# Kernel tuning notes

Measured on AMD Instinct MI355X. Metric: run time of the kernel, lower is better.

Reference implementation:

```python
"""Hybrid bidirectional encoder trunk (Hymba-style parallel head groups).

Each layer: RMSNorm -> one combined input projection whose columns are split
between two head groups that read the same normalised input:
  group A: 2-D neighbourhood attention over the (ROWS x GRID_W) token grid,
           min(8, ROWS) x 16 clamped window, keys/values gathered per query row,
           learned per-head relative-position bias over the 2-D offset;
  group B: sliding-window grouped-query attention (|t - s| <= 128) with ALiBi
           distance penalty and a learned per-head sink logit, banded blocks;
-> per-group RMSNorm -> concat -> one output projection -> residual add.
Then RMSNorm -> gated MLP with a centred width-3 depthwise convolution between
the up-projection and the SiLU gate -> residual add. Final RMSNorm.

Inputs:  x_prompt (BATCH, SEQ, D_MODEL), x_sample (DEC_BATCH, DEC_SEQ, D_MODEL)
Outputs: y_prompt (BATCH, SEQ, D_MODEL), y_sample (DEC_BATCH, DEC_SEQ, D_MODEL)
"""
import math
import jax, jax.numpy as jnp
from jax import lax
import numpy as np

D_MODEL = 1024
BATCH = 1
SEQ = 16384
DEPTH = 2
DEC_BATCH = 2
DEC_SEQ = 16384

HEAD_DIM = 64
H_A = 8
D_A = H_A * HEAD_DIM
H_B = 8
H_KV = 2
GROUP = H_B // H_KV
D_B = H_B * HEAD_DIM
D_KV = H_KV * HEAD_DIM
D_MIX = D_A + D_B
W_IN_COLS = 3 * D_A + D_B + 2 * D_KV
GRID_W = 64
KH_MAX = 8
KW = 16
WINDOW = 128
BLOCK = 128
D_FF = 2816
CONV_W = 3
EPS = 1e-6


def rmsnorm(x, g):
    xf = x.astype(jnp.float32)
    inv = lax.rsqrt(jnp.mean(xf * xf, axis=-1, keepdims=True) + EPS)
    return (xf * inv).astype(x.dtype) * g


def neighbourhood_attention(q, k, v, rpb):
    B, T = q.shape[0], q.shape[1]
    rows = T // GRID_W
    kh = min(KH_MAX, rows)
    scale = 1.0 / math.sqrt(HEAD_DIM)
    q = q.reshape(B, rows, GRID_W, H_A, HEAD_DIM)
    k = k.reshape(B, rows, GRID_W, H_A, HEAD_DIM)
    v = v.reshape(B, rows, GRID_W, H_A, HEAD_DIM)
    cols = np.arange(GRID_W)
    col_start = np.clip(cols - KW // 2, 0, GRID_W - KW)
    col_idx = col_start[:, None] + np.arange(KW)
    dc = jnp.asarray(col_idx - cols[:, None] + (KW - 1))

    def row_step(r):
        rs = jnp.clip(r - kh // 2, 0, rows - kh)
        q_r = lax.dynamic_index_in_dim(q, r, axis=1, keepdims=False)
        k_w = lax.dynamic_slice_in_dim(k, rs, kh, axis=1)[:, :, col_idx]
        v_w = lax.dynamic_slice_in_dim(v, rs, kh, axis=1)[:, :, col_idx]
        dr = rs + jnp.arange(kh) - r + (KH_MAX - 1)
        bias = rpb[:, dr[:, None, None], dc[None]]
        bias = bias.transpose(0, 2, 1, 3).astype(jnp.float32)
        s = jnp.einsum('bqhd,brqwhd->bhqrw', q_r, k_w).astype(jnp.float32) * scale + bias[None]
        p = jax.nn.softmax(s.reshape(B, H_A, GRID_W, kh * KW), axis=-1)
        p = p.reshape(B, H_A, GRID_W, kh, KW).astype(v.dtype)
        return jnp.einsum('bhqrw,brqwhd->bqhd', p, v_w)

    out = lax.map(row_step, jnp.arange(rows))
    return out.transpose(1, 0, 2, 3, 4).reshape(B, T, D_A)


def sliding_window_attention(q, k, v, sinks):
    B, T = q.shape[0], q.shape[1]
    nb = T // BLOCK
    scale = 1.0 / math.sqrt(HEAD_DIM)
    slopes = jnp.exp2(-8.0 * jnp.arange(1, H_B + 1, dtype=jnp.float32) / H_B)
    slope = slopes.reshape(H_KV, GROUP)[None, :, :, None, None]
    sink = sinks.astype(jnp.float32).reshape(H_KV, GROUP)[None, :, :, None]
    q = q.reshape(B, nb, BLOCK, H_KV, GROUP, HEAD_DIM)
    pad = ((0, 0), (BLOCK, BLOCK), (0, 0), (0, 0))
    kp = jnp.pad(k, pad)
    vp = jnp.pad(v, pad)

    def block_step(i):
        q_i = lax.dynamic_index_in_dim(q, i, axis=1, keepdims=False)
        k_i = lax.dynamic_slice_in_dim(kp, i * BLOCK, 3 * BLOCK, axis=1)
        v_i = lax.dynamic_slice_in_dim(vp, i * BLOCK, 3 * BLOCK, axis=1)
        t = i * BLOCK + jnp.arange(BLOCK)
        s_pos = (i - 1) * BLOCK + jnp.arange(3 * BLOCK)
        dist = jnp.abs(t[:, None] - s_pos[None, :])
        valid = (dist <= WINDOW) & (s_pos >= 0)[None, :] & (s_pos < T)[None, :]
        logits = jnp.einsum('bqkgd,bskd->bkgqs', q_i, k_i).astype(jnp.float32) * scale
        logits = logits - slope * dist.astype(jnp.float32)
        logits = jnp.where(valid, logits, -jnp.inf)
        m = jnp.maximum(jnp.max(logits, axis=-1), sink)
        e = jnp.exp(logits - m[..., None])
        denom = jnp.sum(e, axis=-1) + jnp.exp(sink - m)
        p = (e / denom[..., None]).astype(v.dtype)
        return jnp.einsum('bkgqs,bskd->bqkgd', p, v_i).reshape(B, BLOCK, D_B)

    out = lax.map(block_step, jnp.arange(nb))
    return out.transpose(1, 0, 2, 3).reshape(B, T, D_B)


def dwconv3(u, w, b):
    up = jnp.pad(u, ((0, 0), (1, 1), (0, 0)))
    return up[:, :-2] * w[0] + up[:, 1:-1] * w[1] + up[:, 2:] * w[2] + b


def trunk(x, norm_mix, w_in, rpb, sinks, norm_grp, w_out, norm_ffn, w_up, conv_w, conv_b, w_down, norm_final):
    B, T = x.shape[0], x.shape[1]
    for l in range(DEPTH):
        h = rmsnorm(x, norm_mix[l])
        proj = h @ w_in[l]
        o = 0
        qa = proj[..., o:o + D_A].reshape(B, T, H_A, HEAD_DIM); o += D_A
        ka = proj[..., o:o + D_A].reshape(B, T, H_A, HEAD_DIM); o += D_A
        va = proj[..., o:o + D_A].reshape(B, T, H_A, HEAD_DIM); o += D_A
        qb = proj[..., o:o + D_B].reshape(B, T, H_B, HEAD_DIM); o += D_B
        kb = proj[..., o:o + D_KV].reshape(B, T, H_KV, HEAD_DIM); o += D_KV
        vb = proj[..., o:o + D_KV].reshape(B, T, H_KV, HEAD_DIM)
        out_a = neighbourhood_attention(qa, ka, va, rpb[l])
        out_b = sliding_window_attention(qb, kb, vb, sinks[l])
        out_a = rmsnorm(out_a, norm_grp[l, :D_A])
        out_b = rmsnorm(out_b, norm_grp[l, D_A:])
        x = x + jnp.concatenate([out_a, out_b], axis=-1) @ w_out[l]
        h = rmsnorm(x, norm_ffn[l])
        u = dwconv3(h @ w_up[l], conv_w[l], conv_b[l])
        gate, val = u[..., :D_FF], u[..., D_FF:]
        x = x + (jax.nn.silu(gate) * val) @ w_down[l]
    return rmsnorm(x, norm_final)


def setup_inputs(seed: int = 0) -> dict:
    key = jax.random.key(seed)
    ks = jax.random.split(key, 16)
    f32 = jnp.float32
    nrm = lambda k, shape, s: jax.random.normal(k, shape, f32) * s
    return {
        "x_prompt": nrm(ks[0], (BATCH, SEQ, D_MODEL), 1.0),
        "x_sample": nrm(ks[1], (DEC_BATCH, DEC_SEQ, D_MODEL), 1.0),
        "norm_mix": 1.0 + nrm(ks[2], (DEPTH, D_MODEL), 0.02),
        "w_in": nrm(ks[3], (DEPTH, D_MODEL, W_IN_COLS), D_MODEL ** -0.5),
        "rpb": nrm(ks[4], (DEPTH, H_A, 2 * KH_MAX - 1, 2 * KW - 1), 0.5),
        "sinks": nrm(ks[5], (DEPTH, H_B), 0.5),
        "norm_grp": 1.0 + nrm(ks[6], (DEPTH, D_MIX), 0.02),
        "w_out": nrm(ks[7], (DEPTH, D_MIX, D_MODEL), D_MIX ** -0.5),
        "norm_ffn": 1.0 + nrm(ks[8], (DEPTH, D_MODEL), 0.02),
        "w_up": nrm(ks[9], (DEPTH, D_MODEL, 2 * D_FF), D_MODEL ** -0.5),
        "conv_w": nrm(ks[10], (DEPTH, CONV_W, 2 * D_FF), CONV_W ** -0.5),
        "conv_b": nrm(ks[11], (DEPTH, 2 * D_FF), 0.02),
        "w_down": nrm(ks[12], (DEPTH, D_FF, D_MODEL), D_FF ** -0.5),
        "norm_final": 1.0 + nrm(ks[13], (D_MODEL,), 0.02),
    }


def reference(x_prompt, x_sample, norm_mix, w_in, rpb, sinks, norm_grp, w_out, norm_ffn, w_up, conv_w, conv_b, w_down, norm_final):
    y_prompt = trunk(x_prompt, norm_mix, w_in, rpb, sinks, norm_grp, w_out, norm_ffn, w_up, conv_w, conv_b, w_down, norm_final)
    y_sample = trunk(x_sample, norm_mix, w_in, rpb, sinks, norm_grp, w_out, norm_ffn, w_up, conv_w, conv_b, w_down, norm_final)
    return (y_prompt, y_sample)
```

## Files before the change

### kernel.hip

```cpp
#include <hip/hip_runtime.h>
#include <cstdio>
#include <cstdint>

#ifndef MK_N_LAUNCHES
#define MK_N_LAUNCHES 1
#endif

#ifndef REP_MASK
#define REP_MASK 0
#endif
#define LAS __attribute__((address_space(3)))
#define GAS __attribute__((address_space(1)))
typedef unsigned short bf16_t;
typedef short bf16x8 __attribute__((ext_vector_type(8)));
typedef short s16x4 __attribute__((ext_vector_type(4)));
typedef float f32x2 __attribute__((ext_vector_type(2)));
typedef float f32x4 __attribute__((ext_vector_type(4)));
typedef float f32x16 __attribute__((ext_vector_type(16)));
typedef unsigned u32x2 __attribute__((ext_vector_type(2)));
typedef unsigned u32x4 __attribute__((ext_vector_type(4)));
typedef __bf16 bf16x2_t __attribute__((ext_vector_type(2)));

constexpr int SEQ = 16384, NSEQ = 3, M = NSEQ * SEQ;
constexpr int D = 1024, NIN = 2304, DFF = 2816, NUP = 2 * DFF, DEPTH = 2;
constexpr int COL_QA = 0, COL_KA = 512, COL_VA = 1024, COL_QB = 1536, COL_KB = 2048, COL_VB = 2176;
constexpr float EPS = 1e-6f;
constexpr float LOG2E = 1.4426950408889634f;
constexpr float C2 = 0.125f * LOG2E;
constexpr int UPM = 252;
constexpr int MP = M + NSEQ - 1;
constexpr int UP_NM = (MP + UPM - 1) / UPM;

constexpr size_t MiB = 1u << 20;
constexpr size_t WS_CTL = 0, CTL_ZERO_BYTES = 64 * 1024;
constexpr size_t W_IN_B = (size_t)NIN * D * 2, W_OUT_B = (size_t)D * D * 2, W_UP_B = (size_t)NUP * D * 2, W_DN_B = (size_t)D * DFF * 2;
constexpr size_t WS_W = 1 * MiB, W_LAYER_B = W_IN_B + W_OUT_B + W_UP_B + W_DN_B;
constexpr size_t WS_XB = 48 * MiB + 4096;
constexpr size_t WS_SSX = 146 * MiB, WS_SSA = 149 * MiB;
constexpr size_t WS_PROJ = 152 * MiB;
constexpr size_t WS_ATT = 368 * MiB;
constexpr size_t WS_HID = 152 * MiB;
constexpr size_t WS_END = 464 * MiB;
static_assert(WS_W + DEPTH * W_LAYER_B <= 48 * MiB && WS_XB + (size_t)(MP + 300) * D * 2 <= WS_SSX && WS_SSX + (size_t)M * 64 <= WS_SSA && WS_SSA + (size_t)M * 64 <= WS_PROJ, "ws map");
static_assert(WS_PROJ + (size_t)M * NIN * 2 <= WS_ATT && WS_ATT + (size_t)M * D * 2 <= WS_END && WS_HID + (size_t)M * DFF * 2 <= WS_END, "ws map");
constexpr int CW_BAR = 1024;

constexpr int RING_BYTES = 131072;
constexpr int MISC_OFF = RING_BYTES;
constexpr int TAB_OFF = RING_BYTES + 1024;
constexpr int TAB_BYTES = 20 * 1024;
constexpr int LDS_BYTES = TAB_OFF + TAB_BYTES;
constexpr int NWAVES = 8;

__device__ __forceinline__ unsigned cvtpk(float lo, float hi) { f32x2 v = {lo, hi}; bf16x2_t b = __builtin_convertvector(v, bf16x2_t); return __builtin_bit_cast(unsigned, b); }
__device__ __forceinline__ float wave_sum(float v) {
#pragma unroll
    for (int o = 1; o < 64; o <<= 1) v += __shfl_xor(v, o);
    return v;
}
__device__ __forceinline__ float dpp_shr1(float x) { return __int_as_float(__builtin_amdgcn_update_dpp(0, __float_as_int(x), 0x111, 0xf, 0xf, true)); }
__device__ __forceinline__ float dpp_shl1(float x) { return __int_as_float(__builtin_amdgcn_update_dpp(0, __float_as_int(x), 0x101, 0xf, 0xf, true)); }
__device__ __forceinline__ float swap_max(float v) { auto rr = __builtin_amdgcn_permlane32_swap(__float_as_uint(v), __float_as_uint(v), false, false); return fmaxf(__uint_as_float(rr[0]), __uint_as_float(rr[1])); }
__device__ __forceinline__ float swap_sum(float v) { auto rr = __builtin_amdgcn_permlane32_swap(__float_as_uint(v), __float_as_uint(v), false, false); return __uint_as_float(rr[0]) + __uint_as_float(rr[1]); }
#define LDS_WAIT() asm volatile("s_waitcnt lgkmcnt(0)" ::: "memory")
#define VM_WAIT() asm volatile("s_waitcnt vmcnt(0)" ::: "memory")

namespace pg8 {
constexpr int BM = 256, BK = 64, HALF = 128, HTB = HALF * BK * 2, NXCD = 8, WGM = 8;
__host__ __device__ __forceinline__ int lds_byte(int r, int c) { const int st = (r >> 4) * 2 + (c >> 5), rr = r & 15, cc = c & 31, ob = rr * 64 + cc * 2; return st * 1024 + (ob ^ (((ob >> 9) & 1) << 5)); }
__host__ __device__ __forceinline__ void stage_rc(int b, int& R, int& C) { const int st = b / 1024, sb = b % 1024, swz = sb ^ (((sb >> 9) & 1) << 5); R = (st >> 1) * 16 + swz / 64; C = (st & 1) * 32 + (swz % 64) / 2; }
__host__ __device__ __forceinline__ int perm32(int rho) { const int n = rho >> 4, i = rho & 15; return 8 * (i >> 2) + 4 * n + (i & 3); }

struct Unit { int pm, pn; };
struct Gemm { const char* A; const char* Bt; int K; long a_tstep, a_hstep, b_tstep, b_hstep; int amap; long a_pad; };

struct StaticOrder {
    int nM, nN, nwg, G, c;
    __device__ void init(int nM_, int nN_, int G_, int c_) { nM = nM_; nN = nN_; nwg = nM * nN; G = G_; c = c_; }
    __device__ bool next(int i, Unit& u) const {
        const long L = (long)i * G + c; if (L >= nwg) return false;
        int wgid = (int)L; { const int q = nwg / NXCD, r = nwg % NXCD, xcd = wgid % NXCD, off = wgid / NXCD; wgid = (xcd < r ? xcd * (q + 1) : r * (q + 1) + (xcd - r) * q) + off; }
        const int nig = WGM * nN, gid = wgid / nig, fm = gid * WGM, gsz = (nM - fm) < WGM ? (nM - fm) : WGM;
        u.pm = fm + ((wgid % nig) % gsz); u.pn = (wgid % nig) / gsz; return true;
    }
};

template <class Epi, bool ALIGN_EPI>
__device__ __forceinline__ void gemm_phase(LAS unsigned char* lds, const Gemm g, const StaticOrder& S, const Epi& E) {
    int tid_ = threadIdx.x; asm volatile("" : "+v"(tid_));
    const int tid = tid_, wid = __builtin_amdgcn_readfirstlane(tid >> 6), lane = tid & 63, wr = wid >> 2, wc = wid & 3, fr = lane & 15, fq = lane >> 4;
    const int K = g.K, nt = K / BK;
    unsigned voffA[2], voffB[2];
#pragma unroll
    for (int i = 0; i < 2; ++i) { int R, C; stage_rc(tid * 16 + i * 8192, R, C); const int Rb = (R & ~31) + perm32(R & 31);
        const int Ra = g.amap ? (126 * (R >> 6) + 8 * (R & 15) + ((R >> 4) & 3)) : R;
        voffA[i] = (unsigned)(Ra * K + C) * 2u; voffB[i] = (unsigned)(Rb * K + C) * 2u; }
    const size_t kstep = (size_t)(BK * 2);
    const size_t ahs = (size_t)g.a_hstep, bhs = (size_t)g.b_hstep;
    const unsigned ldsw = (unsigned)wid * 1024u;
    const int aoff = lds_byte(wr * 64 + fr, fq * 8), boff = lds_byte(wc * 32 + fr, fq * 8);
#define PG8_SA(b, h) (((b) * 2 + (h)) * HTB)
#define PG8_SB(b, h) ((4 + (b) * 2 + (h)) * HTB)
#define PG8_STAGE(bufoff, gbase, voff) do { _Pragma("unroll") for (int _i = 0; _i < 2; ++_i) \
        __builtin_amdgcn_global_load_lds((const unsigned*)((const char*)(gbase) + (voff)[_i]), (LAS unsigned*)(lds + (bufoff) + ldsw + _i * 8192), 16, 0, 0); } while (0)
#define PG8_LDA(dst, b, h) do { _Pragma("unroll") for (int m = 0; m < 4; ++m) _Pragma("unroll") for (int k = 0; k < 2; ++k) dst[m][k] = *(const LAS bf16x8*)(lds + PG8_SA(b, h) + aoff + m * 2048 + k * 1024); } while (0)
#define PG8_LDB(dst, b, h) do { _Pragma("unroll") for (int n = 0; n < 2; ++n) _Pragma("unroll") for (int k = 0; k < 2; ++k) dst[n][k] = *(const LAS bf16x8*)(lds + PG8_SB(b, h) + boff + n * 2048 + k * 1024); } while (0)
#define PG8_MMA(ai, bj, At, Bt) do { __builtin_amdgcn_s_setprio(1); _Pragma("unroll") for (int m = 0; m < 4; ++m) _Pragma("unroll") for (int n = 0; n < 2; ++n) _Pragma("unroll") for (int k = 0; k < 2; ++k) \
        acc[ai][bj][m][n] = __builtin_amdgcn_mfma_f32_16x16x32_bf16(Bt[n][k], At[m][k], acc[ai][bj][m][n], 0, 0, 0); __builtin_amdgcn_s_setprio(0); } while (0)
#define PG8_WAIT_V(n) asm volatile("s_waitcnt vmcnt(" #n ")" ::: "memory")
#define PG8_WAIT_L(n) asm volatile("s_waitcnt lgkmcnt(" #n ")" ::: "memory")
#define PG8_BAR __builtin_amdgcn_s_barrier()
#define PG8_SCHED __builtin_amdgcn_sched_barrier(0)
    Unit cur, nxt; int ui = 0;
    if (!S.next(0, cur)) return;
    f32x4 acc[2][2][4][2];
#pragma unroll
    for (int a = 0; a < 2; ++a)
#pragma unroll
        for (int b = 0; b < 2; ++b)
#pragma unroll
            for (int m = 0; m < 4; ++m)
#pragma unroll
                for (int n = 0; n < 2; ++n) acc[a][b][m][n] = (f32x4){0.f, 0.f, 0.f, 0.f};
    bf16x8 At[4][2], B0[2][2], B1[2][2];
    const char* cA = g.A + (size_t)cur.pm * g.a_tstep + (size_t)(cur.pm >> 6) * g.a_pad; const char* cB = g.Bt + (size_t)cur.pn * g.b_tstep;
    PG8_STAGE(PG8_SB(0, 0), cB, voffB); PG8_STAGE(PG8_SB(0, 1), cB + bhs, voffB); PG8_STAGE(PG8_SA(0, 0), cA, voffA); PG8_STAGE(PG8_SA(0, 1), cA + ahs, voffA);
    if (wr == 1) PG8_BAR;
    PG8_WAIT_V(2); PG8_BAR;
    PG8_STAGE(PG8_SB(1, 0), cB + kstep, voffB); PG8_STAGE(PG8_SA(1, 0), cA + kstep, voffA); PG8_STAGE(PG8_SB(1, 1), cB + bhs + kstep, voffB);
    PG8_WAIT_V(6); PG8_BAR;
    for (;;) {
        const bool has_next = S.next(ui + 1, nxt);
        const char* nA = has_next ? g.A + (size_t)nxt.pm * g.a_tstep + (size_t)(nxt.pm >> 6) * g.a_pad : cA; const char* nB = has_next ? g.Bt + (size_t)nxt.pn * g.b_tstep : cB;
        for (int th = 0; th < nt; th += (Epi::MIDK ? nt / 2 : nt)) {
        if constexpr (Epi::MIDK) { if (th) E.midk(acc, ui, wr, fr); }
        for (int t = th; t < th + (Epi::MIDK ? nt / 2 : nt); t += 2) {
            const bool last = (t == nt - 2);
            const char* a1 = cA + (size_t)(t + 1) * kstep;
            const char* a2 = last ? nA : cA + (size_t)(t + 2) * kstep; const char* b2 = last ? nB : cB + (size_t)(t + 2) * kstep;
            const char* a3 = a2 + kstep; const char* b3 = b2 + kstep;
            PG8_LDB(B0, 0, 0); PG8_LDB(B1, 0, 1); PG8_SCHED; PG8_LDA(At, 0, 0); PG8_STAGE(PG8_SA(1, 1), a1 + ahs, voffA);
            PG8_WAIT_V(8); PG8_WAIT_L(0); PG8_BAR; PG8_MMA(0, 0, At, B0); PG8_MMA(0, 1, At, B1); PG8_BAR; PG8_SCHED;
            PG8_LDA(At, 0, 1); PG8_STAGE(PG8_SB(0, 0), b2, voffB); PG8_STAGE(PG8_SB(0, 1), b2 + bhs, voffB); PG8_STAGE(PG8_SA(0, 0), a2, voffA);
            PG8_WAIT_V(8); PG8_WAIT_L(0); PG8_BAR; PG8_MMA(1, 0, At, B0); PG8_MMA(1, 1, At, B1); PG8_BAR; PG8_SCHED;
            PG8_LDB(B0, 1, 0); PG8_LDB(B1, 1, 1); PG8_SCHED; PG8_LDA(At, 1, 0); PG8_STAGE(PG8_SA(0, 1), a2 + ahs, voffA);
            PG8_WAIT_V(8); PG8_WAIT_L(0); PG8_BAR; PG8_MMA(0, 0, At, B0); PG8_MMA(0, 1, At, B1); PG8_BAR; PG8_SCHED;
            PG8_LDA(At, 1, 1); PG8_STAGE(PG8_SB(1, 0), b3, voffB); PG8_STAGE(PG8_SB(1, 1), b3 + bhs, voffB); PG8_STAGE(PG8_SA(1, 0), a3, voffA);
            PG8_WAIT_V(8); PG8_WAIT_L(0); PG8_BAR; PG8_MMA(1, 0, At, B0); PG8_MMA(1, 1, At, B1); PG8_BAR; PG8_SCHED;
        }
        }
        if constexpr (ALIGN_EPI) { if (wr == 0) PG8_BAR; }
        E(acc, cur, ui, wr, wc, fr, fq);
        if (!has_next) break;
#pragma unroll
        for (int a = 0; a < 2; ++a)
#pragma unroll
            for (int b = 0; b < 2; ++b)
#pragma unroll
                for (int m = 0; m < 4; ++m)
#pragma unroll
                    for (int n = 0; n < 2; ++n) acc[a][b][m][n] = (f32x4){0.f, 0.f, 0.f, 0.f};
        cur = nxt; cA = nA; cB = nB; ++ui;
        if constexpr (ALIGN_EPI) { if (wr == 1) PG8_BAR; }
    }
    PG8_WAIT_V(0);
    if constexpr (!ALIGN_EPI) { if (wr == 0) PG8_BAR; }
    PG8_BAR;
#undef PG8_SA
#undef PG8_SB
#undef PG8_STAGE
#undef PG8_LDA
#undef PG8_LDB
#undef PG8_MMA
#undef PG8_WAIT_V
#undef PG8_WAIT_L
#undef PG8_BAR
#undef PG8_SCHED
}

struct EpiProj {
    static constexpr bool MIDK = false;
    bf16_t* O; const LAS float* rs;
    __device__ __forceinline__ void operator()(const f32x4 (&acc)[2][2][4][2], const Unit& u, int ui, int wr, int wc, int fr, int fq) const {
        const float sct = (u.pn < 2 || u.pn == 6 || u.pn == 7) ? C2 : 1.0f;
        const LAS float* rsu = rs + ui * 256;
#pragma unroll
        for (int ai = 0; ai < 2; ++ai)
#pragma unroll
            for (int m = 0; m < 4; ++m) { const int row = ai * HALF + wr * 64 + m * 16 + fr; const float sc = rsu[row] * sct;
                bf16_t* rowp = O + (size_t)(u.pm * BM + row) * NIN + u.pn * BM + wc * 32 + 8 * fq;
#pragma unroll
                for (int bj = 0; bj < 2; ++bj) { const f32x4 v0 = acc[ai][bj][m][0] * sc, v1 = acc[ai][bj][m][1] * sc;
                    u32x4 w; w.x = cvtpk(v0[0], v0[1]); w.y = cvtpk(v0[2], v0[3]); w.z = cvtpk(v1[0], v1[1]); w.w = cvtpk(v1[2], v1[3]);
                    *(u32x4*)(rowp + bj * HALF) = w; } }
    }
};
__device__ __forceinline__ float bf_lo(unsigned w) { return __uint_as_float(w << 16); }
__device__ __forceinline__ float bf_hi(unsigned w) { return __uint_as_float(w & 0xffff0000u); }
template <bool GRP> struct EpiRes {
    static constexpr bool MIDK = GRP;
    bf16_t* xb; float* ssx; const LAS f32x2* rs2;
    __device__ __forceinline__ void midk(f32x4 (&acc)[2][2][4][2], int ui, int wr, int fr) const {
        const LAS f32x2* rsu = rs2 + ui * 256;
#pragma unroll
        for (int ai = 0; ai < 2; ++ai)
#pragma unroll
            for (int m = 0; m < 4; ++m) { const float ra = rsu[ai * HALF + wr * 64 + m * 16 + fr].x;
#pragma unroll
                for (int bj = 0; bj < 2; ++bj)
#pragma unroll
                    for (int n = 0; n < 2; ++n) acc[ai][bj][m][n] *= ra; }
    }
    __device__ __forceinline__ void operator()(const f32x4 (&acc)[2][2][4][2], const Unit& u, int ui, int wr, int wc, int fr, int fq) const {
        const int row0 = wr * 64 + fr, col0 = u.pn * BM + wc * 32 + 8 * fq;
        GAS bf16_t* xp = (GAS bf16_t*)xb + (size_t)(u.pm * BM + (u.pm >> 6) + row0) * D + col0;
        GAS float* sp = (GAS float*)ssx + (size_t)(u.pm * BM + row0) * 16 + u.pn * 4 + wc;
        const LAS f32x2* rsu = rs2 + ui * 256 + row0;
#pragma unroll
        for (int ai = 0; ai < 2; ++ai)
#pragma unroll
            for (int m = 0; m < 4; ++m) {
                float sc = 1.0f; if constexpr (GRP) sc = rsu[ai * HALF + m * 16].y;
                float ss = 0.f;
#pragma unroll
                for (int bj = 0; bj < 2; ++bj) {
                    const u32x4 rw = *(const GAS u32x4*)(xp + bj * HALF);
                    const f32x4 r0 = (f32x4){bf_lo(rw.x), bf_hi(rw.x), bf_lo(rw.y), bf_hi(rw.y)}, r1 = (f32x4){bf_lo(rw.z), bf_hi(rw.z), bf_lo(rw.w), bf_hi(rw.w)};
                    const f32x4 v0 = r0 + acc[ai][bj][m][0] * sc, v1 = r1 + acc[ai][bj][m][1] * sc;
                    u32x4 w; w.x = cvtpk(v0[0], v0[1]); w.y = cvtpk(v0[2], v0[3]); w.z = cvtpk(v1[0], v1[1]); w.w = cvtpk(v1[2], v1[3]);
                    *(GAS u32x4*)(xp + bj * HALF) = w;
                    ss += (v0[0] * v0[0] + v0[1] * v0[1]) + (v0[2] * v0[2] + v0[3] * v0[3]) + (v1[0] * v1[0] + v1[1] * v1[1]) + (v1[2] * v1[2] + v1[3] * v1[3]); }
                ss += __shfl_xor(ss, 16); ss += __shfl_xor(ss, 32);
                if (fq == 0) *sp = ss;
                const int adv = (m == 3) ? (HALF - 48) : 16;
                xp += (size_t)adv * D; sp += adv * 16;
                asm volatile("" : "+v"(xp), "+v"(sp));
                if (m & 1) asm volatile("" ::: "memory"); }
    }
};
struct EpiUp {
    static constexpr bool MIDK = false;
    bf16_t* hid; const float* cw; const float* cb; const LAS float* rs;
    __device__ __forceinline__ void operator()(const f32x4 (&acc)[2][2][4][2], const Unit& u, int ui, int wr, int wc, int fr, int fq) const {
        const LAS float* rsu = rs + ui * 256 + wr * 64 + fr;
        float inv[8];
#pragma unroll
        for (int q = 0; q < 8; ++q) inv[q] = rsu[(q >> 2) * HALF + (q & 3) * 16];
        const int p0 = UPM * u.pm - 1 + 126 * wr + 8 * fr;
        const int cg = u.pn * HALF + wc * 32 + 8 * fq;
#pragma unroll
        for (int n = 0; n < 2; ++n) {
            const int c0 = cg + 4 * n;
            const GAS float* wp = (const GAS float*)cw + c0; const GAS float* bp = (const GAS float*)cb + c0;
            asm volatile("" : "+v"(wp), "+v"(bp));
            const f32x4 w0g = *(const GAS f32x4*)(wp), w1g = *(const GAS f32x4*)(wp + NUP), w2g = *(const GAS f32x4*)(wp + 2 * NUP), bg = *(const GAS f32x4*)(bp);
            const f32x4 w0v = *(const GAS f32x4*)(wp + DFF), w1v = *(const GAS f32x4*)(wp + NUP + DFF), w2v = *(const GAS f32x4*)(wp + 2 * NUP + DFF), bv = *(const GAS f32x4*)(bp + DFF);
            unsigned pk[8][2];
#pragma unroll
            for (int ep = 0; ep < 2; ++ep) {
                float rr[2][8];
#pragma unroll
                for (int e2 = 0; e2 < 2; ++e2) { const int e = 2 * ep + e2;
                    float xg[8], xv[8];
#pragma unroll
                    for (int q = 0; q < 8; ++q) { xg[q] = acc[q >> 2][0][q & 3][n][e] * inv[q]; xv[q] = acc[q >> 2][1][q & 3][n][e] * inv[q]; }
                    const float ug0 = dpp_shr1(xg[7]), uv0 = dpp_shr1(xv[7]), dg7 = dpp_shl1(xg[0]), dv7 = dpp_shl1(xv[0]);
#pragma unroll
                    for (int q = 0; q < 8; ++q) {
                        const float ug = q ? xg[q ? q - 1 : 0] : ug0, uv = q ? xv[q ? q - 1 : 0] : uv0, dg = (q < 7) ? xg[q < 7 ? q + 1 : 7] : dg7, dv = (q < 7) ? xv[q < 7 ? q + 1 : 7] : dv7;
                        const float gc = __builtin_fmaf(w0g[e], ug, __builtin_fmaf(w1g[e], xg[q], __builtin_fmaf(w2g[e], dg, bg[e])));
                        const float vc = __builtin_fmaf(w0v[e], uv, __builtin_fmaf(w1v[e], xv[q], __builtin_fmaf(w2v[e], dv, bv[e])));
                        const float sg = gc * __builtin_amdgcn_rcpf(1.0f + __builtin_amdgcn_exp2f(-LOG2E * gc));
                        rr[e2][q] = sg * vc; }
                }
#pragma unroll
                for (int q = 0; q < 8; ++q) pk[q][ep] = cvtpk(rr[0][q], rr[1][q]);
                __builtin_amdgcn_sched_barrier(0);
            }
#pragma unroll
            for (int q = 0; q < 8; ++q) { const int j = 8 * fr + q; int p = p0 + q; asm volatile("" : "+v"(p));
                const int tok = p - (p > SEQ ? 1 : 0) - (p > 2 * SEQ + 1 ? 1 : 0);
                if (j >= 1 && j <= 126 && p < MP && p != SEQ && p != 2 * SEQ + 1) { u32x2 w; w.x = pk[q][0]; w.y = pk[q][1]; *(GAS u32x2*)((GAS bf16_t*)hid + (size_t)tok * DFF + c0) = w; } }
            __builtin_amdgcn_sched_barrier(0);
        }
    }
};
}

namespace att {
constexpr int PITCH = NIN * 2;
template <int MODE>
__device__ __forceinline__ void wave_unit(LAS unsigned char* wl, const bf16_t* proj, bf16_t* attn, float* ssa,
                                          int qtok0, int qcol, int kcol, int vcol, int ktok0, int ntiles,
                                          const LAS float* rpbh, int dr0, float slope2, float sink2, int outcol, int sscol, int lane) {
    const int r32 = lane & 31, hi = lane >> 5;
    LAS unsigned char* Ks = wl; LAS unsigned char* Vs = wl + 8192;
    const char* kg = (const char*)(proj + (size_t)ktok0 * NIN + kcol) + (size_t)lane * PITCH;
    const char* vg = (const char*)(proj + (size_t)ktok0 * NIN + vcol) + (size_t)(lane >> 2) * PITCH + (lane & 3) * 16;
#define DMA_K(t) do { _Pragma("unroll") for (int c_ = 0; c_ < 8; ++c_) __builtin_amdgcn_global_load_lds((const unsigned*)(kg + (size_t)(t) * 64 * PITCH + c_ * 16), (LAS unsigned*)(Ks + c_ * 1024), 16, 0, 0); } while (0)
#define DMA_V(t) do { _Pragma("unroll") for (int p_ = 0; p_ < 8; ++p_) __builtin_amdgcn_global_load_lds((const unsigned*)(vg + (size_t)(t) * 64 * PITCH + (size_t)(p_ & 3) * 16 * PITCH + (p_ >> 2) * 64), (LAS unsigned*)(Vs + p_ * 1024), 16, 0, 0); } while (0)
    DMA_K(0); DMA_V(0);
    bf16x8 qr[2][4];
#pragma unroll
    for (int sub = 0; sub < 2; ++sub)
#pragma unroll
        for (int d0 = 0; d0 < 4; ++d0) qr[sub][d0] = *(const bf16x8*)(proj + (size_t)(qtok0 + 32 * sub + r32) * NIN + qcol + 16 * d0 + 8 * hi);
    f32x16 o[2][2];
#pragma unroll
    for (int a = 0; a < 2; ++a)
#pragma unroll
        for (int b = 0; b < 2; ++b)
#pragma unroll
            for (int r = 0; r < 16; ++r) o[a][b][r] = 0.f;
    float mrun[2], lrun[2];
    mrun[0] = mrun[1] = (MODE == 1) ? sink2 : -1e30f;
    lrun[0] = lrun[1] = (MODE == 1 && hi == 0) ? 1.0f : 0.0f;
    const LAS unsigned char* kp = Ks + hi * 1024 + r32 * 16;
    const LAS unsigned char* vp = Vs + ((lane >> 4) & 1) * 32 + (lane & 3) * 8 + (4 * hi + ((lane & 15) >> 2)) * 64;
    const float NEG = -INFINITY;
    for (int t = 0; t < ntiles; ++t) {
        const bool more = (t + 1 < ntiles);
        asm volatile("s_waitcnt vmcnt(8)" ::: "memory");
#pragma unroll
        for (int sub = 0; sub < 2; ++sub) {
            f32x16 p0, p1;
#pragma unroll
            for (int r = 0; r < 16; ++r) { p0[r] = 0.f; p1[r] = 0.f; }
            {
            bf16x8 kf[8];
#pragma unroll
            for (int d0 = 0; d0 < 4; ++d0) { kf[2 * d0] = *(const LAS bf16x8*)(kp + d0 * 2048); kf[2 * d0 + 1] = *(const LAS bf16x8*)(kp + d0 * 2048 + 512); }
            if (sub == 1) { LDS_WAIT(); if (more) DMA_K(t + 1); }
#pragma unroll
            for (int d0 = 0; d0 < 4; ++d0) { p0 = __builtin_amdgcn_mfma_f32_32x32x16_bf16(kf[2 * d0], qr[sub][d0], p0, 0, 0, 0); p1 = __builtin_amdgcn_mfma_f32_32x32x16_bf16(kf[2 * d0 + 1], qr[sub][d0], p1, 0, 0, 0); }
            }
            if (MODE == 0) {
                const int c = 32 * sub + r32; const int cs = min(max(c - 8, 0), 48);
                const LAS float* bl = rpbh + (dr0 + t) * 32 + (15 - c + 4 * hi);
                const int rel = 4 * hi - cs;
#pragma unroll
                for (int r = 0; r < 16; ++r) { const int ko = (r & 3) + 8 * (r >> 2);
                    const float b0 = bl[ko], b1 = bl[ko + 32];
                    p0[r] = ((unsigned)(rel + ko) < 16u) ? p0[r] + b0 : NEG;
                    p1[r] = ((unsigned)(rel + ko + 32) < 16u) ? p1[r] + b1 : NEG; }
            } else {
                const float dq = (float)((qtok0 + 32 * sub + r32) - (ktok0 + 64 * t) - 4 * hi);
#pragma unroll
                for (int r = 0; r < 16; ++r) { const int ko = (r & 3) + 8 * (r >> 2);
                    const float d0_ = __builtin_fabsf(dq - (float)ko), d1_ = __builtin_fabsf(dq - (float)(ko + 32));
                    p0[r] = (d0_ <= 128.f) ? p0[r] - slope2 * d0_ : NEG;
                    p1[r] = (d1_ <= 128.f) ? p1[r] - slope2 * d1_ : NEG; }
            }
            float tm = fmaxf(p0[0], p1[0]);
#pragma unroll
            for (int r = 1; r < 16; ++r) tm = fmaxf(tm, fmaxf(p0[r], p1[r]));
            tm = swap_max(tm);
            const float mn = fmaxf(mrun[sub], tm);
            const float alpha = __builtin_amdgcn_exp2f(mrun[sub] - mn);
            mrun[sub] = mn;
            float rsum = 0.f;
#pragma unroll
            for (int r = 0; r < 16; ++r) { p0[r] = __builtin_amdgcn_exp2f(p0[r] - mn); p1[r] = __builtin_amdgcn_exp2f(p1[r] - mn); rsum += p0[r] + p1[r]; }
            lrun[sub] = lrun[sub] * alpha + rsum;
#pragma unroll
            for (int d0 = 0; d0 < 2; ++d0)
#pragma unroll
                for (int r = 0; r < 16; ++r) o[sub][d0][r] *= alpha;
            u32x4 pw[4];
#pragma unroll
            for (int i = 0; i < 4; ++i) { pw[0][i] = cvtpk(p0[2 * i], p0[2 * i + 1]); pw[1][i] = cvtpk(p0[8 + 2 * i], p0[8 + 2 * i + 1]); pw[2][i] = cvtpk(p1[2 * i], p1[2 * i + 1]); pw[3][i] = cvtpk(p1[8 + 2 * i], p1[8 + 2 * i + 1]); }
            if (sub == 0) asm volatile("s_waitcnt vmcnt(0)" ::: "memory");
#pragma unroll
            for (int d0 = 0; d0 < 2; ++d0)
#pragma unroll
                for (int ks = 0; ks < 4; ++ks) {
                    const s16x4 lo = __builtin_bit_cast(s16x4, __builtin_amdgcn_ds_read_tr16_b64_v4i16((LAS s16x4*)(vp + d0 * 4096 + ks * 1024)));
                    const s16x4 hh = __builtin_bit_cast(s16x4, __builtin_amdgcn_ds_read_tr16_b64_v4i16((LAS s16x4*)(vp + d0 * 4096 + ks * 1024 + 512)));
                    const bf16x8 vf = (bf16x8){lo[0], lo[1], lo[2], lo[3], hh[0], hh[1], hh[2], hh[3]};
                    o[sub][d0] = __builtin_amdgcn_mfma_f32_32x32x16_bf16(vf, __builtin_bit_cast(bf16x8, pw[ks]), o[sub][d0], 0, 0, 0); }
        }
        LDS_WAIT();
        if (more) DMA_V(t + 1);
    }
#undef DMA_K
#undef DMA_V
#pragma unroll
    for (int sub = 0; sub < 2; ++sub) {
        const float lt = swap_sum(lrun[sub]); const float il = 1.0f / lt;
        const int tok = qtok0 + 32 * sub + r32;
        float ss = 0.f;
#pragma unroll
        for (int d0 = 0; d0 < 2; ++d0)
#pragma unroll
            for (int g4 = 0; g4 < 4; ++g4) { const float a = o[sub][d0][4 * g4] * il, b = o[sub][d0][4 * g4 + 1] * il, c = o[sub][d0][4 * g4 + 2] * il, d = o[sub][d0][4 * g4 + 3] * il;
                ss += (a * a + b * b) + (c * c + d * d);
                u32x2 w; w.x = cvtpk(a, b); w.y = cvtpk(c, d);
                *(u32x2*)(attn + (size_t)tok * D + outcol + 32 * d0 + 8 * g4 + 4 * hi) = w; }
        ss = swap_sum(ss);
        if (hi == 0) ssa[(size_t)tok * 16 + sscol] = ss;
    }
}
}

#define XB_TMO      128
#define XB_XCNT(j)  (256  + 64 * (j))
#define XB_XSUB(j)  (1280 + 64 * (j))
#define XB_XGEN(j)  (2304 + 64 * (j))
#define XB_TOP      3328
#define XB_TOPGEN   3392
#define XCD_BAR_WORDS 3456
#define XB_SPIN_CAP (1u << 20)
__device__ __forceinline__ unsigned xb_ld(unsigned* p)              { return __hip_atomic_load(p, __ATOMIC_RELAXED, __HIP_MEMORY_SCOPE_AGENT); }
__device__ __forceinline__ unsigned xb_add(unsigned* p, unsigned v) { return __hip_atomic_fetch_add(p, v, __ATOMIC_RELAXED, __HIP_MEMORY_SCOPE_AGENT); }
__device__ __forceinline__ unsigned xb_xcc_id() { return (unsigned)__builtin_amdgcn_s_getreg((3 << 11) | 20) & 0xFu; }
#define XB_SPIN(cond, bar) do { unsigned _sp = 0; while (cond) { __builtin_amdgcn_s_sleep(1); \
    if ((++_sp & 255u) == 0u) { if (xb_ld(&(bar)[XB_TMO])) break; if (_sp > XB_SPIN_CAP) { atomicAdd(&(bar)[XB_TMO], 1u); break; } } } } while (0)
struct XcdBarrier { unsigned* bar; unsigned x; volatile LAS unsigned* st; };
__device__ __forceinline__ XcdBarrier xcd_barrier_post(unsigned* bar, volatile LAS unsigned* st) {
    XcdBarrier b; b.bar = bar; b.x = xb_xcc_id(); b.st = st;
    if (threadIdx.x == 0) (void)xb_add(&bar[XB_XCNT(b.x)], 1u);
    return b;
}
__device__ __forceinline__ void xcd_barrier_complete(unsigned* bar, unsigned x, unsigned& nloc, unsigned& nx) {
    const unsigned G = gridDim.x * gridDim.y * gridDim.z;
    unsigned sum, cnt, mine, sp = 0u;
    for (;;) {
        sum = 0u; cnt = 0u; mine = 0u;
#pragma unroll
        for (unsigned j = 0; j < 16; ++j) { const unsigned c = xb_ld(&bar[XB_XCNT(j)]); sum += c; cnt += (c > 0u) ? 1u : 0u; mine = (j == x) ? c : mine; }
        if (sum == G) break;
        __builtin_amdgcn_s_sleep(1);
        if ((++sp & 255u) == 0u) { if (xb_ld(&bar[XB_TMO])) break; if (sp > XB_SPIN_CAP) { atomicAdd(&bar[XB_TMO], 1u); break; } }
    }
    nloc = mine > 0u ? mine : 1u; nx = cnt > 0u ? cnt : 1u;
}
__device__ __forceinline__ void xcd_barrier(const XcdBarrier& b) {
    asm volatile("s_waitcnt vmcnt(0)" ::: "memory");
    __syncthreads();
    if (threadIdx.x == 0) {
        unsigned* bar = b.bar;
        __builtin_amdgcn_s_waitcnt(0);
        unsigned nloc = b.st[0], nx = b.st[1];
        if (nloc == 0u) { xcd_barrier_complete(bar, b.x, nloc, nx); b.st[0] = nloc; b.st[1] = nx; }
        const unsigned old = xb_add(&bar[XB_XSUB(b.x)], 1u);
        const unsigned gen = old / nloc;
        if (old + 1u == (gen + 1u) * nloc) {
            __builtin_amdgcn_fence(__ATOMIC_RELEASE, "agent");
            asm volatile("s_waitcnt vmcnt(0)" ::: "memory");
            const unsigned og = xb_add(&bar[XB_TOP], 1u);
            const unsigned tg = og / nx;
            if (og + 1u == (tg + 1u) * nx) xb_add(&bar[XB_TOPGEN], 1u);
            else XB_SPIN(xb_ld(&bar[XB_TOPGEN]) == tg, bar);
            __builtin_amdgcn_fence(__ATOMIC_ACQUIRE, "agent");
            xb_add(&bar[XB_XGEN(b.x)], 1u);
            asm volatile("s_waitcnt vmcnt(0)" ::: "memory");
        } else {
            XB_SPIN(xb_ld(&bar[XB_XGEN(b.x)]) == gen, bar);
            __builtin_amdgcn_fence(__ATOMIC_ACQUIRE, "agent");
            asm volatile("s_waitcnt vmcnt(0)" ::: "memory");
        }
    }
    __syncthreads();
}

struct Args { const float* in[14]; float* out; unsigned char* ws; int ph_lo, ph_hi, li, pad; };
constexpr int N_PHASES = 2 + 5 * DEPTH;

__device__ __forceinline__ void transpose_item(const float* W, const float* gain, int K, int N, bf16_t* WT, LAS float* scr, int item, int lane) {
    const int nblk = N / 32, kb = item / nblk, nb = item % nblk, k0 = 64 * kb, n0 = 32 * nb;
#pragma unroll 8
    for (int i = 0; i < 32; ++i) { const int kk = 2 * i + (lane >> 5); const float gk = gain ? gain[k0 + kk] : 1.0f; scr[kk * 33 + (lane & 31)] = W[(size_t)(k0 + kk) * N + n0 + (lane & 31)] * gk; }
    LDS_WAIT(); asm volatile("" ::: "memory");
    const int c = lane & 7;
#pragma unroll
    for (int j = 0; j < 4; ++j) { const int n = (lane >> 3) + 8 * j; const LAS float* s = scr + (8 * c) * 33 + n;
        u32x4 o; o.x = cvtpk(s[0 * 33], s[1 * 33]); o.y = cvtpk(s[2 * 33], s[3 * 33]); o.z = cvtpk(s[4 * 33], s[5 * 33]); o.w = cvtpk(s[6 * 33], s[7 * 33]);
        *(u32x4*)(WT + (size_t)(n0 + n) * K + k0 + 8 * c) = o; }
    LDS_WAIT(); asm volatile("" ::: "memory");
}

__global__ void __launch_bounds__(NWAVES * 64, 2) fwd_kernel(Args args) {
    extern __shared__ __attribute__((aligned(16))) unsigned char lds_raw[];
    LAS unsigned char* lds = (LAS unsigned char*)lds_raw;
    volatile LAS unsigned* MISC = (volatile LAS unsigned*)(lds + MISC_OFF);
    const int G = gridDim.x; const int bx = blockIdx.x; const int vcu = (G % 8 == 0) ? (bx % 8) * (G / 8) + bx / 8 : bx;
    unsigned char* ws = args.ws;
    unsigned* ctl = (unsigned*)(ws + WS_CTL);
    const float* x_p = args.in[0]; const float* x_s = args.in[1];
    const float* norm_mix = args.in[2]; const float* w_in = args.in[3]; const float* rpb = args.in[4]; const float* sinks = args.in[5];
    const float* norm_grp = args.in[6]; const float* w_out = args.in[7]; const float* norm_ffn = args.in[8]; const float* w_up = args.in[9];
    const float* conv_w = args.in[10]; const float* conv_b = args.in[11]; const float* w_down = args.in[12]; const float* norm_final = args.in[13];
    float* out = args.out;
    bf16_t* XB = (bf16_t*)(ws + WS_XB); float* SSX = (float*)(ws + WS_SSX); float* SSA = (float*)(ws + WS_SSA);
    bf16_t* PROJ = (bf16_t*)(ws + WS_PROJ); bf16_t* ATT = (bf16_t*)(ws + WS_ATT); bf16_t* HID = (bf16_t*)(ws + WS_HID);

    for (int u = threadIdx.x; u < 256; u += NWAVES * 64) ((LAS unsigned*)(lds + MISC_OFF))[u] = 0u;
    __syncthreads();
    XcdBarrier bar; bar.bar = ctl + CW_BAR; bar.x = 0; bar.st = nullptr;
    if (MK_N_LAUNCHES == 1) bar = xcd_barrier_post(ctl + CW_BAR, MISC + 8);
    const int lo = args.ph_lo, hi_ph = args.ph_hi;
#define PHASE_IDS int tid_ = threadIdx.x; asm volatile("" : "+v"(tid_)); const int tid = tid_, lane = tid & 63, wave = __builtin_amdgcn_readfirstlane(tid >> 6); const int gw = vcu * NWAVES + wave, NGW = G * NWAVES; (void)lane; (void)gw; (void)NGW
#ifndef PH_MASK
#define PH_MASK 0x7f
#endif
#define KIND(k) ((k) == 0 ? 0 : ((k) == N_PHASES - 1 ? 6 : 1 + ((k) - 1) % 5))
#define IN(k) (((PH_MASK >> KIND(k)) & 1) && lo <= (k) && (k) < hi_ph)
#define SEAM(k) do { if (IN(k) && IN((k) + 1)) xcd_barrier(bar); } while (0)

    if (IN(0)) {
        PHASE_IDS;
        LAS float* scr = (LAS float*)(lds + wave * 16384);
        constexpr int I_IN = (D / 64) * (NIN / 32), I_OUT = (D / 64) * (D / 32), I_UP = (D / 64) * (NUP / 32), I_DN = (DFF / 64) * (D / 32), I_L = I_IN + I_OUT + I_UP + I_DN;
        for (int it = gw; it < DEPTH * I_L; it += NGW) {
            const int l = it / I_L; int r = it % I_L;
            unsigned char* wl = ws + WS_W + (size_t)l * W_LAYER_B;
            if (r < I_IN) { transpose_item(w_in + (size_t)l * D * NIN, norm_mix + l * D, D, NIN, (bf16_t*)wl, scr, r, lane); continue; } r -= I_IN;
            if (r < I_OUT) { transpose_item(w_out + (size_t)l * D * D, norm_grp + l * D, D, D, (bf16_t*)(wl + W_IN_B), scr, r, lane); continue; } r -= I_OUT;
            if (r < I_UP) { transpose_item(w_up + (size_t)l * D * NUP, norm_ffn + l * D, D, NUP, (bf16_t*)(wl + W_IN_B + W_OUT_B), scr, r, lane); continue; } r -= I_UP;
            transpose_item(w_down + (size_t)l * DFF * D, nullptr, DFF, D, (bf16_t*)(wl + W_IN_B + W_OUT_B + W_UP_B), scr, r, lane);
        }
        for (int m = gw; m < M; m += NGW) {
            const float* xr = (m < SEQ) ? x_p + (size_t)m * D : x_s + (size_t)(m - SEQ) * D;
            f32x4 v[4]; float s = 0.f;
#pragma unroll
            for (int j = 0; j < 4; ++j) { v[j] = *(const f32x4*)(xr + 4 * lane + 256 * j); s += (v[j][0] * v[j][0] + v[j][1] * v[j][1]) + (v[j][2] * v[j][2] + v[j][3] * v[j][3]); }
            s = wave_sum(s);
#pragma unroll
            for (int j = 0; j < 4; ++j) { u32x2 w; w.x = cvtpk(v[j][0], v[j][1]); w.y = cvtpk(v[j][2], v[j][3]); *(u32x2*)(XB + (size_t)(m + m / SEQ) * D + 4 * lane + 256 * j) = w; }
            if (lane < 16) SSX[(size_t)m * 16 + lane] = s * (1.0f / 16.0f);
        }
        for (int z = gw; z < 3 + 300; z += NGW) {
            const long prow = (z == 0) ? -1 : (z == 1) ? SEQ : (z == 2) ? 2 * SEQ + 1 : (long)MP + (z - 3);
#pragma unroll
            for (int j = 0; j < 4; ++j) *(u32x2*)(XB + prow * D + 4 * lane + 256 * j) = (u32x2){0u, 0u};
        }
    }
    SEAM(0);

    for (int l = 0; l < DEPTH; ++l) {
        const int pb = 1 + 5 * l;
        const unsigned char* wl = ws + WS_W + (size_t)l * W_LAYER_B;
        const char* Win_t = (const char*)wl; const char* Wout_t = (const char*)(wl + W_IN_B); const char* Wup_t = (const char*)(wl + W_IN_B + W_OUT_B); const char* Wdn_t = (const char*)(wl + W_IN_B + W_OUT_B + W_UP_B);

        for (int rep = 0; rep <= ((REP_MASK >> 1) & 1); ++rep) if (IN(pb)) {
            PHASE_IDS;
            pg8::StaticOrder S; S.init(M / 256, NIN / 256, G, bx);
            LAS float* tab = (LAS float*)(lds + TAB_OFF);
            { pg8::Unit u; for (int i = tid >> 8; S.next(i, u); i += 2) { const int row = tid & 255; const float* p = SSX + (size_t)(u.pm * 256 + row) * 16;
                const f32x4 a = *(const f32x4*)p, b = *(const f32x4*)(p + 4), c = *(const f32x4*)(p + 8), d = *(const f32x4*)(p + 12);
                const float s = ((a[0] + a[1]) + (a[2] + a[3])) + ((b[0] + b[1]) + (b[2] + b[3])) + ((c[0] + c[1]) + (c[2] + c[3])) + ((d[0] + d[1]) + (d[2] + d[3]));
                tab[i * 256 + row] = 1.0f / sqrtf(s * (1.0f / D) + EPS); } }
            __syncthreads();
            pg8::Gemm g{(const char*)XB, Win_t, D, 256L * D * 2, 128L * D * 2, 256L * D * 2, 128L * D * 2, 0, (long)D * 2};
            pg8::EpiProj E{PROJ, tab};
            pg8::gemm_phase<pg8::EpiProj, true>(lds, g, S, E);
        }
        SEAM(pb);

        for (int rep = 0; rep <= ((REP_MASK >> 2) & 1); ++rep) if (IN(pb + 1)) {
            PHASE_IDS;
            LAS float* tab = (LAS float*)(lds + TAB_OFF);
            for (int i = tid; i < 8 * 15 * 32; i += NWAVES * 64) { const int h = i / 480, rem = i % 480, dr = rem >> 5, o = rem & 31;
                tab[i] = (o < 31) ? rpb[((size_t)(l * 8 + h) * 15 + dr) * 31 + o] * LOG2E : 0.f; }
            __syncthreads();
            LAS unsigned char* wl_ = lds + wave * 16384;
            for (int n = vcu; n < 768; n += G) {
                const int r8 = n & 31, h = (n >> 5) & 7, sq = n >> 8; const int r = 8 * r8 + wave; const int rs = min(max(r - 4, 0), 248);
                att::wave_unit<0>(wl_, PROJ, ATT, SSA, sq * SEQ + r * 64, COL_QA + h * 64, COL_KA + h * 64, COL_VA + h * 64, sq * SEQ + rs * 64, 8,
                                  tab + h * 480, rs - r + 7, 0.f, 0.f, h * 64, h, lane);
            }
            for (int n = vcu; n < 768; n += G) {
                const int tt2 = n & 127, kvh = (n >> 7) & 1, sq = n >> 8; const int hb = 4 * kvh + (wave >> 1), tt = 2 * tt2 + (wave & 1);
                const int t0 = 64 * tt; const int s_lo = max(t0 - 128, 0), s_hi = min(t0 + 192, SEQ);
                const float slope2 = __builtin_amdgcn_exp2f(-(float)(hb + 1)) * LOG2E; const float sink2 = sinks[l * 8 + hb] * LOG2E;
                att::wave_unit<1>(wl_, PROJ, ATT, SSA, sq * SEQ + t0, COL_QB + hb * 64, COL_KB + kvh * 64, COL_VB + kvh * 64, sq * SEQ + s_lo, (s_hi - s_lo) >> 6,
                                  nullptr, 0, slope2, sink2, 512 + hb * 64, 8 + hb, lane);
            }
            __syncthreads();
        }
        SEAM(pb + 1);

        if (IN(pb + 2)) {
            PHASE_IDS;
            pg8::StaticOrder S; S.init(M / 256, D / 256, G, bx);
            LAS f32x2* tab = (LAS f32x2*)(lds + TAB_OFF);
            { pg8::Unit u; for (int i = tid >> 8; S.next(i, u); i += 2) { const int row = tid & 255; const float* p = SSA + (size_t)(u.pm * 256 + row) * 16;
                const f32x4 a = *(const f32x4*)p, b = *(const f32x4*)(p + 4), c = *(const f32x4*)(p + 8), d = *(const f32x4*)(p + 12);
                const float sa = ((a[0] + a[1]) + (a[2] + a[3])) + ((b[0] + b[1]) + (b[2] + b[3])), sb = ((c[0] + c[1]) + (c[2] + c[3])) + ((d[0] + d[1]) + (d[2] + d[3]));
                const float ia = 1.0f / sqrtf(sa * (1.0f / 512.f) + EPS), ib = 1.0f / sqrtf(sb * (1.0f / 512.f) + EPS);
                tab[i * 256 + row] = (f32x2){ia / ib, ib}; } }
            __syncthreads();
            pg8::Gemm g{(const char*)ATT, Wout_t, D, 256L * D * 2, 128L * D * 2, 256L * D * 2, 128L * D * 2, 0, 0L};
            pg8::EpiRes<true> E{XB, SSX, tab};
            pg8::gemm_phase<pg8::EpiRes<true>, true>(lds, g, S, E);
        }
        SEAM(pb + 2);

        for (int rep = 0; rep <= ((REP_MASK >> 4) & 1); ++rep) if (IN(pb + 3)) {
            PHASE_IDS;
            pg8::StaticOrder S; S.init(UP_NM, DFF / 128, G, bx);
            LAS float* tab = (LAS float*)(lds + TAB_OFF);
            { pg8::Unit u; for (int i = tid >> 8; S.next(i, u); i += 2) { const int row = tid & 255; const int ai = row >> 7, wr = (row >> 6) & 1, m = (row >> 4) & 3, fr = row & 15;
                const int pp = UPM * u.pm - 1 + 126 * wr + 8 * fr + 4 * ai + m; float v = 0.f;
                const int tok = pp - (pp > SEQ ? 1 : 0) - (pp > 2 * SEQ + 1 ? 1 : 0);
                if (pp >= 0 && pp < MP && pp != SEQ && pp != 2 * SEQ + 1) { const float* p = SSX + (size_t)tok * 16;
                    const f32x4 a = *(const f32x4*)p, b = *(const f32x4*)(p + 4), c = *(const f32x4*)(p + 8), d = *(const f32x4*)(p + 12);
                    const float s = ((a[0] + a[1]) + (a[2] + a[3])) + ((b[0] + b[1]) + (b[2] + b[3])) + ((c[0] + c[1]) + (c[2] + c[3])) + ((d[0] + d[1]) + (d[2] + d[3]));
                    v = 1.0f / sqrtf(s * (1.0f / D) + EPS); }
                tab[i * 256 + row] = v; } }
            __syncthreads();
            pg8::Gemm g{(const char*)(XB - D), Wup_t, D, (long)UPM * D * 2, 4L * D * 2, 128L * D * 2, (long)DFF * D * 2, 1, 0L};
            pg8::EpiUp E{HID, conv_w + (size_t)l * 3 * NUP, conv_b + (size_t)l * NUP, tab};
            pg8::gemm_phase<pg8::EpiUp, true>(lds, g, S, E);
        }
        SEAM(pb + 3);

        if (IN(pb + 4)) {
            PHASE_IDS;
            pg8::StaticOrder S; S.init(M / 256, D / 256, G, bx);
            pg8::Gemm g{(const char*)HID, Wdn_t, DFF, 256L * DFF * 2, 128L * DFF * 2, 256L * DFF * 2, 128L * DFF * 2, 0, 0L};
            pg8::EpiRes<false> E{XB, SSX, nullptr};
            pg8::gemm_phase<pg8::EpiRes<false>, true>(lds, g, S, E);
        }
        SEAM(pb + 4);
    }

    if (IN(N_PHASES - 1)) {
        PHASE_IDS;
        for (int m = gw; m < M; m += NGW) {
            float s = SSX[(size_t)m * 16 + (lane & 15)];
            s += __shfl_xor(s, 1); s += __shfl_xor(s, 2); s += __shfl_xor(s, 4); s += __shfl_xor(s, 8);
            const float inv = 1.0f / sqrtf(s * (1.0f / D) + EPS);
            const GAS bf16_t* xr = (const GAS bf16_t*)XB + (size_t)(m + m / SEQ) * D; GAS float* orow = (GAS float*)out + (size_t)m * D;
#pragma unroll
            for (int j = 0; j < 2; ++j) { const u32x4 rw = *(const GAS u32x4*)(xr + 8 * lane + 512 * j);
                const f32x4 g0 = *(const GAS f32x4*)((const GAS float*)norm_final + 8 * lane + 512 * j), g1 = *(const GAS f32x4*)((const GAS float*)norm_final + 8 * lane + 512 * j + 4);
                const f32x4 v0 = (f32x4){pg8::bf_lo(rw.x), pg8::bf_hi(rw.x), pg8::bf_lo(rw.y), pg8::bf_hi(rw.y)}, v1 = (f32x4){pg8::bf_lo(rw.z), pg8::bf_hi(rw.z), pg8::bf_lo(rw.w), pg8::bf_hi(rw.w)};
                *(GAS f32x4*)(orow + 8 * lane + 512 * j) = v0 * inv * g0; *(GAS f32x4*)(orow + 8 * lane + 512 * j + 4) = v1 * inv * g1; }
        }
    }
#undef IN
#undef SEAM
}

extern "C" void kernel_launch(void* const* d_in, const int* in_sizes, int n_in, void* d_out, int out_size, void* d_ws, size_t ws_size, hipStream_t stream) {
    static int grid = 0;
    if (grid == 0) {
        if (n_in != 14 || in_sizes[0] != SEQ * D || in_sizes[1] != 2 * SEQ * D || out_size != M * D || ws_size < WS_END) {
            fprintf(stderr, "kernel_launch: unexpected shapes (n_in %d, in0 %d, in1 %d, out %d, ws %zu; need ws >= %zu); nothing launched\n", n_in, n_in > 0 ? in_sizes[0] : -1, n_in > 1 ? in_sizes[1] : -1, out_size, ws_size, (size_t)WS_END);
            grid = -1; return; }
        int dev = 0, cus = 0;
        if (hipGetDevice(&dev) != hipSuccess || hipDeviceGetAttribute(&cus, hipDeviceAttributeMultiprocessorCount, dev) != hipSuccess) { fprintf(stderr, "kernel_launch: device query failed\n"); grid = -1; return; }
        if (hipFuncSetAttribute((const void*)fwd_kernel, hipFuncAttributeMaxDynamicSharedMemorySize, LDS_BYTES) != hipSuccess) { fprintf(stderr, "kernel_launch: hipFuncSetAttribute failed\n"); grid = -1; return; }
        int per_cu = 0;
        if (hipOccupancyMaxActiveBlocksPerMultiprocessor(&per_cu, (const void*)fwd_kernel, NWAVES * 64, LDS_BYTES) != hipSuccess || per_cu < 1)
            fprintf(stderr, "kernel_launch: note: occupancy query reports %d workgroups per CU\n", per_cu);
        (void)hipGetLastError();
        grid = cus;
    }
    if (grid < 0) return;
    if (hipMemsetAsync((char*)d_ws + WS_CTL, 0, CTL_ZERO_BYTES, stream) != hipSuccess) { fprintf(stderr, "kernel_launch: memset failed\n"); return; }
    Args a{};
    for (int i = 0; i < 14; ++i) a.in[i] = (const float*)d_in[i];
    a.out = (float*)d_out; a.ws = (unsigned char*)d_ws;
    if (MK_N_LAUNCHES == 1) {
        a.ph_lo = 0; a.ph_hi = N_PHASES; a.li = 0;
        hipLaunchKernelGGL(fwd_kernel, dim3(grid), dim3(NWAVES * 64), LDS_BYTES, stream, a);
    } else {
        for (int p = 0; p < N_PHASES; ++p) { a.ph_lo = p; a.ph_hi = p + 1; a.li = p; hipLaunchKernelGGL(fwd_kernel, dim3(grid), dim3(NWAVES * 64), LDS_BYTES, stream, a); }
    }
    const hipError_t le = hipPeekAtLastError();
    if (le != hipSuccess) fprintf(stderr, "kernel_launch: launch failed: %s\n", hipGetErrorName(le));
}
```

Before: 2.969 ms.

## Share K/V tiles across waves in attention and stage conv weights in LDS

Result: faster. 2.806 ms (-5.5%).

```diff
diff --git a/kernel.hip b/kernel.hip
--- a/kernel.hip
+++ b/kernel.hip
@@ -27,6 +27,9 @@
 constexpr float EPS = 1e-6f;
 constexpr float LOG2E = 1.4426950408889634f;
 constexpr float C2 = 0.125f * LOG2E;
+#ifndef UP_WGM
+#define UP_WGM 8
+#endif
 constexpr int UPM = 252;
 constexpr int MP = M + NSEQ - 1;
 constexpr int UP_NM = (MP + UPM - 1) / UPM;
@@ -48,7 +51,7 @@
 constexpr int RING_BYTES = 131072;
 constexpr int MISC_OFF = RING_BYTES;
 constexpr int TAB_OFF = RING_BYTES + 1024;
-constexpr int TAB_BYTES = 20 * 1024;
+constexpr int TAB_BYTES = 26 * 1024;
 constexpr int LDS_BYTES = TAB_OFF + TAB_BYTES;
 constexpr int NWAVES = 8;
 
@@ -63,6 +66,8 @@
 __device__ __forceinline__ float swap_max(float v) { auto rr = __builtin_amdgcn_permlane32_swap(__float_as_uint(v), __float_as_uint(v), false, false); return fmaxf(__uint_as_float(rr[0]), __uint_as_float(rr[1])); }
 __device__ __forceinline__ float swap_sum(float v) { auto rr = __builtin_amdgcn_permlane32_swap(__float_as_uint(v), __float_as_uint(v), false, false); return __uint_as_float(rr[0]) + __uint_as_float(rr[1]); }
 #define LDS_WAIT() asm volatile("s_waitcnt lgkmcnt(0)" ::: "memory")
+__device__ __forceinline__ void glds16(const void* gsrc, unsigned lds_dst) { unsigned keep;
+    asm volatile("s_mov_b32 %0, m0\n\ts_mov_b32 m0, %2\n\ts_nop 0\n\tglobal_load_lds_dwordx4 %1, off\n\ts_mov_b32 m0, %0" : "=&s"(keep) : "v"(gsrc), "s"(lds_dst) : "memory"); }
 #define VM_WAIT() asm volatile("s_waitcnt vmcnt(0)" ::: "memory")
 
 namespace pg8 {
@@ -75,12 +80,12 @@
 struct Gemm { const char* A; const char* Bt; int K; long a_tstep, a_hstep, b_tstep, b_hstep; int amap; long a_pad; };
 
 struct StaticOrder {
-    int nM, nN, nwg, G, c;
-    __device__ void init(int nM_, int nN_, int G_, int c_) { nM = nM_; nN = nN_; nwg = nM * nN; G = G_; c = c_; }
+    int nM, nN, nwg, G, c, wgm;
+    __device__ void init(int nM_, int nN_, int G_, int c_, int wgm_ = WGM) { nM = nM_; nN = nN_; nwg = nM * nN; G = G_; c = c_; wgm = wgm_; }
     __device__ bool next(int i, Unit& u) const {
         const long L = (long)i * G + c; if (L >= nwg) return false;
         int wgid = (int)L; { const int q = nwg / NXCD, r = nwg % NXCD, xcd = wgid % NXCD, off = wgid / NXCD; wgid = (xcd < r ? xcd * (q + 1) : r * (q + 1) + (xcd - r) * q) + off; }
-        const int nig = WGM * nN, gid = wgid / nig, fm = gid * WGM, gsz = (nM - fm) < WGM ? (nM - fm) : WGM;
+        const int nig = wgm * nN, gid = wgid / nig, fm = gid * wgm, gsz = (nM - fm) < wgm ? (nM - fm) : wgm;
         u.pm = fm + ((wgid % nig) % gsz); u.pn = (wgid % nig) / gsz; return true;
     }
 };
@@ -124,6 +129,7 @@
                 for (int n = 0; n < 2; ++n) acc[a][b][m][n] = (f32x4){0.f, 0.f, 0.f, 0.f};
     bf16x8 At[4][2], B0[2][2], B1[2][2];
     const char* cA = g.A + (size_t)cur.pm * g.a_tstep + (size_t)(cur.pm >> 6) * g.a_pad; const char* cB = g.Bt + (size_t)cur.pn * g.b_tstep;
+    if constexpr (Epi::HOOK) E.unit_start(cur, ui, wid, lane);
     PG8_STAGE(PG8_SB(0, 0), cB, voffB); PG8_STAGE(PG8_SB(0, 1), cB + bhs, voffB); PG8_STAGE(PG8_SA(0, 0), cA, voffA); PG8_STAGE(PG8_SA(0, 1), cA + ahs, voffA);
     if (wr == 1) PG8_BAR;
     PG8_WAIT_V(2); PG8_BAR;
@@ -161,6 +167,7 @@
 #pragma unroll
                     for (int n = 0; n < 2; ++n) acc[a][b][m][n] = (f32x4){0.f, 0.f, 0.f, 0.f};
         cur = nxt; cA = nA; cB = nB; ++ui;
+        if constexpr (Epi::HOOK) E.unit_start(cur, ui, wid, lane);
         if constexpr (ALIGN_EPI) { if (wr == 1) PG8_BAR; }
     }
     PG8_WAIT_V(0);
@@ -179,7 +186,7 @@
 }
 
 struct EpiProj {
-    static constexpr bool MIDK = false;
+    static constexpr bool MIDK = false, HOOK = false;
     bf16_t* O; const LAS float* rs;
     __device__ __forceinline__ void operator()(const f32x4 (&acc)[2][2][4][2], const Unit& u, int ui, int wr, int wc, int fr, int fq) const {
         const float sct = (u.pn < 2 || u.pn == 6 || u.pn == 7) ? C2 : 1.0f;
@@ -198,7 +205,7 @@
 __device__ __forceinline__ float bf_lo(unsigned w) { return __uint_as_float(w << 16); }
 __device__ __forceinline__ float bf_hi(unsigned w) { return __uint_as_float(w & 0xffff0000u); }
 template <bool GRP> struct EpiRes {
-    static constexpr bool MIDK = GRP;
+    static constexpr bool MIDK = GRP, HOOK = false;
     bf16_t* xb; float* ssx; const LAS f32x2* rs2;
     __device__ __forceinline__ void midk(f32x4 (&acc)[2][2][4][2], int ui, int wr, int fr) const {
         const LAS f32x2* rsu = rs2 + ui * 256;
@@ -213,9 +220,17 @@
     }
     __device__ __forceinline__ void operator()(const f32x4 (&acc)[2][2][4][2], const Unit& u, int ui, int wr, int wc, int fr, int fq) const {
         const int row0 = wr * 64 + fr, col0 = u.pn * BM + wc * 32 + 8 * fq;
-        GAS bf16_t* xp = (GAS bf16_t*)xb + (size_t)(u.pm * BM + (u.pm >> 6) + row0) * D + col0;
+        GAS bf16_t* xp0 = (GAS bf16_t*)xb + (size_t)(u.pm * BM + (u.pm >> 6) + row0) * D + col0;
         GAS float* sp = (GAS float*)ssx + (size_t)(u.pm * BM + row0) * 16 + u.pn * 4 + wc;
         const LAS f32x2* rsu = rs2 + ui * 256 + row0;
+        u32x4 rw[2][4][2];
+#pragma unroll
+        for (int ai = 0; ai < 2; ++ai)
+#pragma unroll
+            for (int m = 0; m < 4; ++m)
+#pragma unroll
+                for (int bj = 0; bj < 2; ++bj) rw[ai][m][bj] = *(const GAS u32x4*)(xp0 + (size_t)(ai * HALF + m * 16) * D + bj * HALF);
+        GAS bf16_t* xp = xp0;
 #pragma unroll
         for (int ai = 0; ai < 2; ++ai)
 #pragma unroll
@@ -224,8 +239,8 @@
                 float ss = 0.f;
 #pragma unroll
                 for (int bj = 0; bj < 2; ++bj) {
-                    const u32x4 rw = *(const GAS u32x4*)(xp + bj * HALF);
-                    const f32x4 r0 = (f32x4){bf_lo(rw.x), bf_hi(rw.x), bf_lo(rw.y), bf_hi(rw.y)}, r1 = (f32x4){bf_lo(rw.z), bf_hi(rw.z), bf_lo(rw.w), bf_hi(rw.w)};
+                    const u32x4 r = rw[ai][m][bj];
+                    const f32x4 r0 = (f32x4){bf_lo(r.x), bf_hi(r.x), bf_lo(r.y), bf_hi(r.y)}, r1 = (f32x4){bf_lo(r.z), bf_hi(r.z), bf_lo(r.w), bf_hi(r.w)};
                     const f32x4 v0 = r0 + acc[ai][bj][m][0] * sc, v1 = r1 + acc[ai][bj][m][1] * sc;
                     u32x4 w; w.x = cvtpk(v0[0], v0[1]); w.y = cvtpk(v0[2], v0[3]); w.z = cvtpk(v1[0], v1[1]); w.w = cvtpk(v1[2], v1[3]);
                     *(GAS u32x4*)(xp + bj * HALF) = w;
@@ -234,13 +249,17 @@
                 if (fq == 0) *sp = ss;
                 const int adv = (m == 3) ? (HALF - 48) : 16;
                 xp += (size_t)adv * D; sp += adv * 16;
-                asm volatile("" : "+v"(xp), "+v"(sp));
-                if (m & 1) asm volatile("" ::: "memory"); }
+                asm volatile("" : "+v"(xp), "+v"(sp)); }
     }
 };
 struct EpiUp {
-    static constexpr bool MIDK = false;
-    bf16_t* hid; const float* cw; const float* cb; const LAS float* rs;
+    static constexpr bool MIDK = false, HOOK = true;
+    bf16_t* hid; const float* cw; const float* cb; const LAS float* rs; LAS unsigned char* cbuf;
+    __device__ __forceinline__ void unit_start(const Unit& u, int ui, int wid, int lane) const {
+        if (wid < 4) { const int a = 2 * wid + (lane >> 5);
+            const float* src = ((a & 3) < 3 ? cw + (size_t)(a & 3) * NUP : cb) + (a >= 4 ? DFF : 0) + u.pn * HALF + (lane & 31) * 4;
+            glds16(src, (unsigned)__builtin_amdgcn_readfirstlane((unsigned)(uintptr_t)cbuf + (unsigned)((ui & 1) * 4096 + wid * 1024))); }
+    }
     __device__ __forceinline__ void operator()(const f32x4 (&acc)[2][2][4][2], const Unit& u, int ui, int wr, int wc, int fr, int fq) const {
         const LAS float* rsu = rs + ui * 256 + wr * 64 + fr;
         float inv[8];
@@ -251,10 +270,9 @@
 #pragma unroll
         for (int n = 0; n < 2; ++n) {
             const int c0 = cg + 4 * n;
-            const GAS float* wp = (const GAS float*)cw + c0; const GAS float* bp = (const GAS float*)cb + c0;
-            asm volatile("" : "+v"(wp), "+v"(bp));
-            const f32x4 w0g = *(const GAS f32x4*)(wp), w1g = *(const GAS f32x4*)(wp + NUP), w2g = *(const GAS f32x4*)(wp + 2 * NUP), bg = *(const GAS f32x4*)(bp);
-            const f32x4 w0v = *(const GAS f32x4*)(wp + DFF), w1v = *(const GAS f32x4*)(wp + NUP + DFF), w2v = *(const GAS f32x4*)(wp + 2 * NUP + DFF), bv = *(const GAS f32x4*)(bp + DFF);
+            const LAS float* wl = (const LAS float*)(cbuf + (ui & 1) * 4096) + wc * 32 + 8 * fq + 4 * n;
+            const f32x4 w0g = *(const LAS f32x4*)(wl), w1g = *(const LAS f32x4*)(wl + 128), w2g = *(const LAS f32x4*)(wl + 256), bg = *(const LAS f32x4*)(wl + 384);
+            const f32x4 w0v = *(const LAS f32x4*)(wl + 512), w1v = *(const LAS f32x4*)(wl + 640), w2v = *(const LAS f32x4*)(wl + 768), bv = *(const LAS f32x4*)(wl + 896);
             unsigned pk[8][2];
 #pragma unroll
             for (int ep = 0; ep < 2; ++ep) {
@@ -289,117 +307,153 @@
 
 namespace att {
 constexpr int PITCH = NIN * 2;
+constexpr int SLOT = 16384;
+__device__ __forceinline__ float quad_max(float v) {
+    auto a = __builtin_amdgcn_permlane16_swap(__float_as_uint(v), __float_as_uint(v), false, false); v = fmaxf(__uint_as_float(a[0]), __uint_as_float(a[1]));
+    auto b = __builtin_amdgcn_permlane32_swap(__float_as_uint(v), __float_as_uint(v), false, false); return fmaxf(__uint_as_float(b[0]), __uint_as_float(b[1])); }
+__device__ __forceinline__ float quad_sum(float v) {
+    auto a = __builtin_amdgcn_permlane16_swap(__float_as_uint(v), __float_as_uint(v), false, false); v = __uint_as_float(a[0]) + __uint_as_float(a[1]);
+    auto b = __builtin_amdgcn_permlane32_swap(__float_as_uint(v), __float_as_uint(v), false, false); return __uint_as_float(b[0]) + __uint_as_float(b[1]); }
+#define WJ(j) ((j) == 0 ? 0 : (j) == 1 ? 8 : (j) == 2 ? 24 : 32)
 template <int MODE>
-__device__ __forceinline__ void wave_unit(LAS unsigned char* wl, const bf16_t* proj, bf16_t* attn, float* ssa,
-                                          int qtok0, int qcol, int kcol, int vcol, int ktok0, int ntiles,
-                                          const LAS float* rpbh, int dr0, float slope2, float sink2, int outcol, int sscol, int lane) {
-    const int r32 = lane & 31, hi = lane >> 5;
-    LAS unsigned char* Ks = wl; LAS unsigned char* Vs = wl + 8192;
-    const char* kg = (const char*)(proj + (size_t)ktok0 * NIN + kcol) + (size_t)lane * PITCH;
-    const char* vg = (const char*)(proj + (size_t)ktok0 * NIN + vcol) + (size_t)(lane >> 2) * PITCH + (lane & 3) * 16;
-#define DMA_K(t) do { _Pragma("unroll") for (int c_ = 0; c_ < 8; ++c_) __builtin_amdgcn_global_load_lds((const unsigned*)(kg + (size_t)(t) * 64 * PITCH + c_ * 16), (LAS unsigned*)(Ks + c_ * 1024), 16, 0, 0); } while (0)
-#define DMA_V(t) do { _Pragma("unroll") for (int p_ = 0; p_ < 8; ++p_) __builtin_amdgcn_global_load_lds((const unsigned*)(vg + (size_t)(t) * 64 * PITCH + (size_t)(p_ & 3) * 16 * PITCH + (p_ >> 2) * 64), (LAS unsigned*)(Vs + p_ * 1024), 16, 0, 0); } while (0)
-    DMA_K(0); DMA_V(0);
-    bf16x8 qr[2][4];
-#pragma unroll
-    for (int sub = 0; sub < 2; ++sub)
-#pragma unroll
-        for (int d0 = 0; d0 < 4; ++d0) qr[sub][d0] = *(const bf16x8*)(proj + (size_t)(qtok0 + 32 * sub + r32) * NIN + qcol + 16 * d0 + 8 * hi);
-    f32x16 o[2][2];
-#pragma unroll
-    for (int a = 0; a < 2; ++a)
-#pragma unroll
-        for (int b = 0; b < 2; ++b)
-#pragma unroll
-            for (int r = 0; r < 16; ++r) o[a][b][r] = 0.f;
+__device__ __forceinline__ void block_unit(LAS unsigned char* ring, const bf16_t* proj, bf16_t* attn, float* ssa, int lane_, int wave,
+                                           int ktok0, int nT, int kcol, int vcol, int act0, int actn,
+                                           int qtok0, int half, int qcol, const LAS float* rpbh, int dr0, float slope2, float sink2, int outcol, int sscol) {
+    int lane = lane_; asm volatile("" : "+v"(lane));
+    const int qi = lane & 15, g = lane >> 4;
+    const int rl = lane >> 3, cl = lane & 7;
+    const char* kg = (const char*)(proj + (size_t)ktok0 * NIN + kcol) + (size_t)(8 * wave + rl) * PITCH + ((cl ^ ((4 * (wave & 1) + (lane >> 4)) & 7)) << 4);
+    const char* vg = (const char*)(proj + (size_t)ktok0 * NIN + vcol) + (size_t)(8 * wave + rl) * PITCH + ((cl ^ (2 * (lane >> 4))) << 4);
+    const unsigned ring0 = (unsigned)(uintptr_t)ring + (unsigned)wave * 1024u;
+#define DMA_TILE(t) do { const unsigned sl_ = (unsigned)__builtin_amdgcn_readfirstlane(ring0 + (unsigned)((t) % 3) * SLOT); \
+        glds16(kg + (size_t)(t) * 64 * PITCH, sl_); glds16(vg + (size_t)(t) * 64 * PITCH, sl_ + 8192u); } while (0)
+    DMA_TILE(0); if (nT > 1) DMA_TILE(1);
+    bf16x8 qf[2][2];
+#pragma unroll
+    for (int jj = 0; jj < 2; ++jj)
+#pragma unroll
+        for (int ks = 0; ks < 2; ++ks) qf[jj][ks] = *(const GAS bf16x8*)((const GAS bf16_t*)proj + (size_t)(qtok0 + 16 * jj + qi) * NIN + qcol + 32 * ks + 8 * g);
+    __builtin_amdgcn_s_waitcnt(0x0F70);
+    f32x4 o[2][4];
     float mrun[2], lrun[2];
-    mrun[0] = mrun[1] = (MODE == 1) ? sink2 : -1e30f;
-    lrun[0] = lrun[1] = (MODE == 1 && hi == 0) ? 1.0f : 0.0f;
-    const LAS unsigned char* kp = Ks + hi * 1024 + r32 * 16;
-    const LAS unsigned char* vp = Vs + ((lane >> 4) & 1) * 32 + (lane & 3) * 8 + (4 * hi + ((lane & 15) >> 2)) * 64;
+#pragma unroll
+    for (int jj = 0; jj < 2; ++jj) {
+#pragma unroll
+        for (int dt = 0; dt < 4; ++dt) o[jj][dt] = (f32x4){0.f, 0.f, 0.f, 0.f};
+        mrun[jj] = (MODE == 1) ? sink2 : -1e30f; lrun[jj] = (MODE == 1 && g == 0) ? 1.0f : 0.0f; }
+    const int va = (lane & 15) >> 2, vb = lane & 3, sv = (2 * (g & 1) + (va >> 1)) & 3;
+    int kofs[2], kad[2][2], vad[2], relm[2], bofs[2];
+#pragma unroll
+    for (int jj = 0; jj < 2; ++jj) {
+        const int j = 2 * half + jj; const int koff = (MODE == 1) ? 0 : ((j == 0) ? 0 : (j == 1) ? 8 : (j == 2) ? 24 : 32);
+        const int par = (koff >> 3) & 1, s0 = g ^ (qi >> 1);
+        kofs[jj] = koff;
+        kad[jj][0] = (koff + qi) * 128 + ((s0 ^ (4 * par)) << 4); kad[jj][1] = (koff + qi) * 128 + ((s0 ^ (4 * par) ^ 4) << 4);
+        vad[jj] = 8192 + (koff + 4 * g + va) * 128 + vb * 8;
+        const int c = 16 * j + qi, cs = min(max(c - 8, 0), 48);
+        relm[jj] = koff + 4 * g - cs; bofs[jj] = koff + 4 * g - c + 15; }
     const float NEG = -INFINITY;
-    for (int t = 0; t < ntiles; ++t) {
-        const bool more = (t + 1 < ntiles);
-        asm volatile("s_waitcnt vmcnt(8)" ::: "memory");
-#pragma unroll
-        for (int sub = 0; sub < 2; ++sub) {
-            f32x16 p0, p1;
-#pragma unroll
-            for (int r = 0; r < 16; ++r) { p0[r] = 0.f; p1[r] = 0.f; }
-            {
-            bf16x8 kf[8];
-#pragma unroll
-            for (int d0 = 0; d0 < 4; ++d0) { kf[2 * d0] = *(const LAS bf16x8*)(kp + d0 * 2048); kf[2 * d0 + 1] = *(const LAS bf16x8*)(kp + d0 * 2048 + 512); }
-            if (sub == 1) { LDS_WAIT(); if (more) DMA_K(t + 1); }
-#pragma unroll
-            for (int d0 = 0; d0 < 4; ++d0) { p0 = __builtin_amdgcn_mfma_f32_32x32x16_bf16(kf[2 * d0], qr[sub][d0], p0, 0, 0, 0); p1 = __builtin_amdgcn_mfma_f32_32x32x16_bf16(kf[2 * d0 + 1], qr[sub][d0], p1, 0, 0, 0); }
+    constexpr int NH = (MODE == 1) ? 2 : 1;
+    for (int t = 0; t < nT; ++t) {
+        if (t + 1 < nT) asm volatile("s_waitcnt vmcnt(2)" ::: "memory"); else asm volatile("s_waitcnt vmcnt(0)" ::: "memory");
+        __builtin_amdgcn_s_barrier();
+        if (t + 2 < nT) DMA_TILE(t + 2);
+        if (t >= act0 && t < act0 + actn) {
+        const LAS unsigned char* Sl = ring + (t % 3) * SLOT;
+#pragma unroll
+        for (int hf = 0; hf < NH; ++hf) {
+            bf16x8 kf[2][2][2];
+#pragma unroll
+            for (int jj = 0; jj < 2; ++jj)
+#pragma unroll
+                for (int kt = 0; kt < 2; ++kt)
+#pragma unroll
+                    for (int ks = 0; ks < 2; ++ks) kf[jj][kt][ks] = *(const LAS bf16x8*)(Sl + kad[jj][ks] + (32 * hf + 16 * kt) * 128);
+            float bb[2][2][4];
+            if (MODE == 0) {
+#pragma unroll
+                for (int jj = 0; jj < 2; ++jj) { const LAS float* bl = rpbh + (dr0 + t - act0) * 32 + bofs[jj];
+#pragma unroll
+                    for (int kt = 0; kt < 2; ++kt)
+#pragma unroll
+                        for (int e = 0; e < 4; ++e) bb[jj][kt][e] = bl[16 * kt + e]; }
             }
-            if (MODE == 0) {
-                const int c = 32 * sub + r32; const int cs = min(max(c - 8, 0), 48);
-                const LAS float* bl = rpbh + (dr0 + t) * 32 + (15 - c + 4 * hi);
-                const int rel = 4 * hi - cs;
-#pragma unroll
-                for (int r = 0; r < 16; ++r) { const int ko = (r & 3) + 8 * (r >> 2);
-                    const float b0 = bl[ko], b1 = bl[ko + 32];
-                    p0[r] = ((unsigned)(rel + ko) < 16u) ? p0[r] + b0 : NEG;
-                    p1[r] = ((unsigned)(rel + ko + 32) < 16u) ? p1[r] + b1 : NEG; }
-            } else {
-                const float dq = (float)((qtok0 + 32 * sub + r32) - (ktok0 + 64 * t) - 4 * hi);
-#pragma unroll
-                for (int r = 0; r < 16; ++r) { const int ko = (r & 3) + 8 * (r >> 2);
-                    const float d0_ = __builtin_fabsf(dq - (float)ko), d1_ = __builtin_fabsf(dq - (float)(ko + 32));
-                    p0[r] = (d0_ <= 128.f) ? p0[r] - slope2 * d0_ : NEG;
-                    p1[r] = (d1_ <= 128.f) ? p1[r] - slope2 * d1_ : NEG; }
+            s16x4 vlo[2][4], vhi[2][4];
+#pragma unroll
+            for (int jj = 0; jj < 2; ++jj)
+#pragma unroll
+                for (int dt = 0; dt < 4; ++dt) { const LAS unsigned char* vp = Sl + vad[jj] + (32 * hf) * 128 + ((dt ^ sv) << 5);
+                    vlo[jj][dt] = __builtin_bit_cast(s16x4, __builtin_amdgcn_ds_read_tr16_b64_v4i16((LAS s16x4*)(vp)));
+                    vhi[jj][dt] = __builtin_bit_cast(s16x4, __builtin_amdgcn_ds_read_tr16_b64_v4i16((LAS s16x4*)(vp + 2048))); }
+            __builtin_amdgcn_sched_barrier(0);
+            f32x4 s[2][2];
+#pragma unroll
+            for (int jj = 0; jj < 2; ++jj)
+#pragma unroll
+                for (int kt = 0; kt < 2; ++kt) { f32x4 a = (f32x4){0.f, 0.f, 0.f, 0.f};
+                    a = __builtin_amdgcn_mfma_f32_16x16x32_bf16(kf[jj][kt][0], qf[jj][0], a, 0, 0, 0);
+                    s[jj][kt] = __builtin_amdgcn_mfma_f32_16x16x32_bf16(kf[jj][kt][1], qf[jj][1], a, 0, 0, 0); }
+            if (MODE == 0) asm volatile("" : "+v"(bb[0][0][0]), "+v"(bb[0][0][1]), "+v"(bb[0][0][2]), "+v"(bb[0][0][3]), "+v"(bb[0][1][0]), "+v"(bb[0][1][1]), "+v"(bb[0][1][2]), "+v"(bb[0][1][3]),
+                                            "+v"(bb[1][0][0]), "+v"(bb[1][0][1]), "+v"(bb[1][0][2]), "+v"(bb[1][0][3]), "+v"(bb[1][1][0]), "+v"(bb[1][1][1]), "+v"(bb[1][1][2]), "+v"(bb[1][1][3]));
+            u32x4 pw[2];
+#pragma unroll
+            for (int jj = 0; jj < 2; ++jj) {
+                if (MODE == 0) {
+#pragma unroll
+                    for (int kt = 0; kt < 2; ++kt)
+#pragma unroll
+                        for (int e = 0; e < 4; ++e) { const float v = s[jj][kt][e] + bb[jj][kt][e]; s[jj][kt][e] = ((unsigned)(relm[jj] + 16 * kt + e) < 16u) ? v : NEG; }
+                } else {
+                    const float dq = (float)((qtok0 + 16 * jj + qi) - (ktok0 + 64 * t + 32 * hf + 4 * g));
+#pragma unroll
+                    for (int kt = 0; kt < 2; ++kt)
+#pragma unroll
+                        for (int e = 0; e < 4; ++e) { const float dd = __builtin_fabsf(dq - (float)(16 * kt + e)); s[jj][kt][e] = (dd <= 128.f) ? s[jj][kt][e] - slope2 * dd : NEG; }
+                }
+                float tm = fmaxf(fmaxf(fmaxf(s[jj][0][0], s[jj][0][1]), fmaxf(s[jj][0][2], s[jj][0][3])), fmaxf(fmaxf(s[jj][1][0], s[jj][1][1]), fmaxf(s[jj][1][2], s[jj][1][3])));
+                tm = quad_max(tm);
+                const float mn = fmaxf(mrun[jj], tm);
+                const float alpha = __builtin_amdgcn_exp2f(mrun[jj] - mn);
+                mrun[jj] = mn;
+                float rsum = 0.f;
+#pragma unroll
+                for (int kt = 0; kt < 2; ++kt)
+#pragma unroll
+                    for (int e = 0; e < 4; ++e) { s[jj][kt][e] = __builtin_amdgcn_exp2f(s[jj][kt][e] - mn); rsum += s[jj][kt][e]; }
+                lrun[jj] = lrun[jj] * alpha + rsum;
+#pragma unroll
+                for (int dt = 0; dt < 4; ++dt) o[jj][dt] *= alpha;
+                pw[jj].x = cvtpk(s[jj][0][0], s[jj][0][1]); pw[jj].y = cvtpk(s[jj][0][2], s[jj][0][3]); pw[jj].z = cvtpk(s[jj][1][0], s[jj][1][1]); pw[jj].w = cvtpk(s[jj][1][2], s[jj][1][3]);
             }
-            float tm = fmaxf(p0[0], p1[0]);
-#pragma unroll
-            for (int r = 1; r < 16; ++r) tm = fmaxf(tm, fmaxf(p0[r], p1[r]));
-            tm = swap_max(tm);
-            const float mn = fmaxf(mrun[sub], tm);
-            const float alpha = __builtin_amdgcn_exp2f(mrun[sub] - mn);
-            mrun[sub] = mn;
-            float rsum = 0.f;
-#pragma unroll
-            for (int r = 0; r < 16; ++r) { p0[r] = __builtin_amdgcn_exp2f(p0[r] - mn); p1[r] = __builtin_amdgcn_exp2f(p1[r] - mn); rsum += p0[r] + p1[r]; }
-            lrun[sub] = lrun[sub] * alpha + rsum;
-#pragma unroll
-            for (int d0 = 0; d0 < 2; ++d0)
-#pragma unroll
-                for (int r = 0; r < 16; ++r) o[sub][d0][r] *= alpha;
-            u32x4 pw[4];
-#pragma unroll
-            for (int i = 0; i < 4; ++i) { pw[0][i] = cvtpk(p0[2 * i], p0[2 * i + 1]); pw[1][i] = cvtpk(p0[8 + 2 * i], p0[8 + 2 * i + 1]); pw[2][i] = cvtpk(p1[2 * i], p1[2 * i + 1]); pw[3][i] = cvtpk(p1[8 + 2 * i], p1[8 + 2 * i + 1]); }
-            if (sub == 0) asm volatile("s_waitcnt vmcnt(0)" ::: "memory");
-#pragma unroll
-            for (int d0 = 0; d0 < 2; ++d0)
-#pragma unroll
-                for (int ks = 0; ks < 4; ++ks) {
-                    const s16x4 lo = __builtin_bit_cast(s16x4, __builtin_amdgcn_ds_read_tr16_b64_v4i16((LAS s16x4*)(vp + d0 * 4096 + ks * 1024)));
-                    const s16x4 hh = __builtin_bit_cast(s16x4, __builtin_amdgcn_ds_read_tr16_b64_v4i16((LAS s16x4*)(vp + d0 * 4096 + ks * 1024 + 512)));
-                    const bf16x8 vf = (bf16x8){lo[0], lo[1], lo[2], lo[3], hh[0], hh[1], hh[2], hh[3]};
-                    o[sub][d0] = __builtin_amdgcn_mfma_f32_32x32x16_bf16(vf, __builtin_bit_cast(bf16x8, pw[ks]), o[sub][d0], 0, 0, 0); }
-        }
-        LDS_WAIT();
-        if (more) DMA_V(t + 1);
-    }
-#undef DMA_K
-#undef DMA_V
-#pragma unroll
-    for (int sub = 0; sub < 2; ++sub) {
-        const float lt = swap_sum(lrun[sub]); const float il = 1.0f / lt;
-        const int tok = qtok0 + 32 * sub + r32;
+#pragma unroll
+            for (int jj = 0; jj < 2; ++jj)
+#pragma unroll
+                for (int dt = 0; dt < 4; ++dt) {
+                    const bf16x8 vf = (bf16x8){vlo[jj][dt][0], vlo[jj][dt][1], vlo[jj][dt][2], vlo[jj][dt][3], vhi[jj][dt][0], vhi[jj][dt][1], vhi[jj][dt][2], vhi[jj][dt][3]};
+                    o[jj][dt] = __builtin_amdgcn_mfma_f32_16x16x32_bf16(vf, __builtin_bit_cast(bf16x8, pw[jj]), o[jj][dt], 0, 0, 0); }
+            __builtin_amdgcn_sched_barrier(0);
+        }
+        }
+    }
+#undef DMA_TILE
+    if (actn > 0) {
+#pragma unroll
+    for (int jj = 0; jj < 2; ++jj) {
+        const float lt = quad_sum(lrun[jj]); const float il = 1.0f / lt;
+        const int tok = qtok0 + 16 * jj + qi;
         float ss = 0.f;
 #pragma unroll
-        for (int d0 = 0; d0 < 2; ++d0)
-#pragma unroll
-            for (int g4 = 0; g4 < 4; ++g4) { const float a = o[sub][d0][4 * g4] * il, b = o[sub][d0][4 * g4 + 1] * il, c = o[sub][d0][4 * g4 + 2] * il, d = o[sub][d0][4 * g4 + 3] * il;
-                ss += (a * a + b * b) + (c * c + d * d);
-                u32x2 w; w.x = cvtpk(a, b); w.y = cvtpk(c, d);
-                *(u32x2*)(attn + (size_t)tok * D + outcol + 32 * d0 + 8 * g4 + 4 * hi) = w; }
-        ss = swap_sum(ss);
-        if (hi == 0) ssa[(size_t)tok * 16 + sscol] = ss;
-    }
-}
+        for (int dt = 0; dt < 4; ++dt) { const f32x4 v = o[jj][dt] * il;
+            ss += (v[0] * v[0] + v[1] * v[1]) + (v[2] * v[2] + v[3] * v[3]);
+            u32x2 w; w.x = cvtpk(v[0], v[1]); w.y = cvtpk(v[2], v[3]);
+            *(GAS u32x2*)((GAS bf16_t*)attn + (size_t)tok * D + outcol + 16 * dt + 4 * g) = w; }
+        ss = quad_sum(ss);
+        if (g == 0) ((GAS float*)ssa)[(size_t)tok * 16 + sscol] = ss;
+    }
+    }
+    __builtin_amdgcn_s_barrier();
+}
+#undef WJ
 }
 
 #define XB_TMO      128
@@ -507,7 +561,7 @@
 #define IN(k) (((PH_MASK >> KIND(k)) & 1) && lo <= (k) && (k) < hi_ph)
 #define SEAM(k) do { if (IN(k) && IN((k) + 1)) xcd_barrier(bar); } while (0)
 
-    if (IN(0)) {
+    for (int rep = 0; rep <= ((REP_MASK >> 0) & 1); ++rep) if (IN(0)) {
         PHASE_IDS;
         LAS float* scr = (LAS float*)(lds + wave * 16384);
         constexpr int I_IN = (D / 64) * (NIN / 32), I_OUT = (D / 64) * (D / 32), I_UP = (D / 64) * (NUP / 32), I_DN = (DFF / 64) * (D / 32), I_L = I_IN + I_OUT + I_UP + I_DN;
@@ -563,18 +617,20 @@
             for (int i = tid; i < 8 * 15 * 32; i += NWAVES * 64) { const int h = i / 480, rem = i % 480, dr = rem >> 5, o = rem & 31;
                 tab[i] = (o < 31) ? rpb[((size_t)(l * 8 + h) * 15 + dr) * 31 + o] * LOG2E : 0.f; }
             __syncthreads();
-            LAS unsigned char* wl_ = lds + wave * 16384;
-            for (int n = vcu; n < 768; n += G) {
-                const int r8 = n & 31, h = (n >> 5) & 7, sq = n >> 8; const int r = 8 * r8 + wave; const int rs = min(max(r - 4, 0), 248);
-                att::wave_unit<0>(wl_, PROJ, ATT, SSA, sq * SEQ + r * 64, COL_QA + h * 64, COL_KA + h * 64, COL_VA + h * 64, sq * SEQ + rs * 64, 8,
-                                  tab + h * 480, rs - r + 7, 0.f, 0.f, h * 64, h, lane);
+            for (int rp = 0; rp <= ((REP_MASK >> 8) & 1); ++rp)
+            for (int n = vcu; n < 1536; n += G) {
+                const int r4 = n & 63, h = (n >> 6) & 7, sq = n >> 9; const int r0 = 4 * r4, r = r0 + (wave >> 1);
+                const int rs0 = min(max(r0 - 4, 0), 248), rs3 = min(max(r0 - 1, 0), 248), rs = min(max(r - 4, 0), 248);
+                att::block_unit<0>(lds, PROJ, ATT, SSA, lane, wave, sq * SEQ + rs0 * 64, rs3 + 8 - rs0, COL_KA + h * 64, COL_VA + h * 64, rs - rs0, 8,
+                                   sq * SEQ + r * 64 + 32 * (wave & 1), wave & 1, COL_QA + h * 64, tab + h * 480, rs - r + 7, 0.f, 0.f, h * 64, h);
             }
-            for (int n = vcu; n < 768; n += G) {
-                const int tt2 = n & 127, kvh = (n >> 7) & 1, sq = n >> 8; const int hb = 4 * kvh + (wave >> 1), tt = 2 * tt2 + (wave & 1);
-                const int t0 = 64 * tt; const int s_lo = max(t0 - 128, 0), s_hi = min(t0 + 192, SEQ);
+            for (int rp = 0; rp <= ((REP_MASK >> 9) & 1); ++rp)
+            for (int n = vcu; n < 1536; n += G) {
+                const int tt = n & 255, kvh = (n >> 8) & 1, sq = n >> 9; const int hb = 4 * kvh + (wave >> 1), t0 = 64 * tt;
+                const int u_lo = max(t0 - 128, 0), u_hi = min(t0 + 192, SEQ);
                 const float slope2 = __builtin_amdgcn_exp2f(-(float)(hb + 1)) * LOG2E; const float sink2 = sinks[l * 8 + hb] * LOG2E;
-                att::wave_unit<1>(wl_, PROJ, ATT, SSA, sq * SEQ + t0, COL_QB + hb * 64, COL_KB + kvh * 64, COL_VB + kvh * 64, sq * SEQ + s_lo, (s_hi - s_lo) >> 6,
-                                  nullptr, 0, slope2, sink2, 512 + hb * 64, 8 + hb, lane);
+                att::block_unit<1>(lds, PROJ, ATT, SSA, lane, wave, sq * SEQ + u_lo, (u_hi - u_lo) >> 6, COL_KB + kvh * 64, COL_VB + kvh * 64, 0, (u_hi - u_lo) >> 6,
+                                   sq * SEQ + t0 + 32 * (wave & 1), wave & 1, COL_QB + hb * 64, nullptr, 0, slope2, sink2, 512 + hb * 64, 8 + hb);
             }
             __syncthreads();
         }
@@ -598,7 +654,7 @@
 
         for (int rep = 0; rep <= ((REP_MASK >> 4) & 1); ++rep) if (IN(pb + 3)) {
             PHASE_IDS;
-            pg8::StaticOrder S; S.init(UP_NM, DFF / 128, G, bx);
+            pg8::StaticOrder S; S.init(UP_NM, DFF / 128, G, bx, UP_WGM);
             LAS float* tab = (LAS float*)(lds + TAB_OFF);
             { pg8::Unit u; for (int i = tid >> 8; S.next(i, u); i += 2) { const int row = tid & 255; const int ai = row >> 7, wr = (row >> 6) & 1, m = (row >> 4) & 3, fr = row & 15;
                 const int pp = UPM * u.pm - 1 + 126 * wr + 8 * fr + 4 * ai + m; float v = 0.f;
@@ -610,7 +666,7 @@
                 tab[i * 256 + row] = v; } }
             __syncthreads();
             pg8::Gemm g{(const char*)(XB - D), Wup_t, D, (long)UPM * D * 2, 4L * D * 2, 128L * D * 2, (long)DFF * D * 2, 1, 0L};
-            pg8::EpiUp E{HID, conv_w + (size_t)l * 3 * NUP, conv_b + (size_t)l * NUP, tab};
+            pg8::EpiUp E{HID, conv_w + (size_t)l * 3 * NUP, conv_b + (size_t)l * NUP, tab, lds + TAB_OFF + 18 * 1024};
             pg8::gemm_phase<pg8::EpiUp, true>(lds, g, S, E);
         }
         SEAM(pb + 3);
@@ -625,7 +681,7 @@
         SEAM(pb + 4);
     }
 
-    if (IN(N_PHASES - 1)) {
+    for (int rep = 0; rep <= ((REP_MASK >> 6) & 1); ++rep) if (IN(N_PHASES - 1)) {
         PHASE_IDS;
         for (int m = gw; m < M; m += NGW) {
             float s = SSX[(size_t)m * 16 + (lane & 15)];
```
